# Kernel tuning notes

Hardware: AMD Instinct MI355X
Metric: run time of the kernel (lower is better)

## Reference

```python
"""One inference step of a 2-layer hybrid causal decoder trunk, for a prompt group and a sample group sharing all weights.

Layer pattern (trunk layer index l, residual stream shared by all sub-layers):
  even l: x += W_o_ab @ concat(A(h), B(h)),  h = RMSNorm(x), one combined projection h @ w_in_ab -> [qA | kA | vA | uB | vB]
          A = sliding-window (128) grouped-query attention, QK-norm, T5 relative-position bias, per-head sinks
          B = chunked (128) gMLP spatial gating: u * (W_s v + b), W_s causal 128x128 per channel group
  odd l:  x += W_o_c @ (RMSNorm_head(HGRN2(q, f, i)) * sigmoid(g)),  one combined projection -> [q | f | i | g]
  every l: x += SwiGLU(RMSNorm(x))

Inputs:
  x_prompt   (BATCH, SEQ, D_MODEL)            positions 0..SEQ-1
  x_sample   (DEC_BATCH, DEC_SEQ, D_MODEL)    positions PAST_LEN..PAST_LEN+DEC_SEQ-1
  cache_k, cache_v (N_AB_LAYERS, DEC_BATCH, min(WINDOW, PAST_LEN), A_KV_HEADS, A_HEAD_DIM)
             last window rows of keys (after QK-norm) / values of mixer A
  state_hgrn (N_C_LAYERS, DEC_BATCH, C_HEADS, C_KEY_DIM, C_VAL_DIM)  HGRN2 matrix state
  followed by the weights.
Output tuple:
  y_prompt          (BATCH, SEQ, D_MODEL)
  y_sample          (DEC_BATCH, DEC_SEQ, D_MODEL)
  new_k_prompt      (N_AB_LAYERS, BATCH, min(WINDOW, SEQ), A_KV_HEADS, A_HEAD_DIM)
  new_v_prompt      (N_AB_LAYERS, BATCH, min(WINDOW, SEQ), A_KV_HEADS, A_HEAD_DIM)
  new_k_sample      (N_AB_LAYERS, DEC_BATCH, min(WINDOW, PAST_LEN), A_KV_HEADS, A_HEAD_DIM)
  new_v_sample      (N_AB_LAYERS, DEC_BATCH, min(WINDOW, PAST_LEN), A_KV_HEADS, A_HEAD_DIM)
  gmlp_v_prompt     (N_AB_LAYERS, BATCH, rows of final chunk (=128), B_WIDTH)
  gmlp_v_sample     (N_AB_LAYERS, DEC_BATCH, DEC_SEQ, B_WIDTH)   v rows of the new chunk
  state_hgrn_prompt (N_C_LAYERS, BATCH, C_HEADS, C_KEY_DIM, C_VAL_DIM)
  state_hgrn_sample (N_C_LAYERS, DEC_BATCH, C_HEADS, C_KEY_DIM, C_VAL_DIM)
"""
import math
import jax, jax.numpy as jnp
from jax import lax

D_MODEL = 1024
BATCH = 4
SEQ = 4096
DEPTH = 2
DEC_BATCH = 128
DEC_SEQ = 1
PAST_LEN = 8192

N_AB_LAYERS = (DEPTH + 1) // 2
N_C_LAYERS = DEPTH // 2
A_HEADS = 8
A_KV_HEADS = 2
A_HEAD_DIM = 64
A_GROUP = A_HEADS // A_KV_HEADS
WINDOW = 128
ATTN_SCALE = A_HEAD_DIM ** -0.5
NUM_BUCKETS = 32
MAX_DISTANCE = 128
A_Q = A_HEADS * A_HEAD_DIM
A_KV = A_KV_HEADS * A_HEAD_DIM
B_GROUPS = 8
B_GROUP_DIM = 64
B_WIDTH = B_GROUPS * B_GROUP_DIM
B_CHUNK = 128
AB_IN = A_Q + 2 * A_KV + 2 * B_WIDTH
AB_MIX = A_Q + B_WIDTH
C_HEADS = 8
C_KEY_DIM = 128
C_VAL_DIM = D_MODEL // C_HEADS
C_F = C_HEADS * C_KEY_DIM
C_V = C_HEADS * C_VAL_DIM
C_IN = 2 * C_F + 2 * C_V
C_CHUNK = 32
D_FF = ((8 * D_MODEL + 767) // 768) * 256
EPS = 1e-6


def _rms(x, g):
    xf = x.astype(jnp.float32)
    y = xf * lax.rsqrt(jnp.mean(xf * xf, axis=-1, keepdims=True) + EPS)
    return (y * g.astype(jnp.float32)).astype(x.dtype)


def _layernorm(x, g, b):
    xf = x.astype(jnp.float32)
    xc = xf - jnp.mean(xf, axis=-1, keepdims=True)
    y = xc * lax.rsqrt(jnp.mean(xc * xc, axis=-1, keepdims=True) + EPS)
    return (y * g.astype(jnp.float32) + b.astype(jnp.float32)).astype(x.dtype)


def _t5_bucket(dist):
    max_exact = NUM_BUCKETS // 2
    d = jnp.maximum(dist, 0)
    dl = jnp.maximum(d, 1).astype(jnp.float32)
    large = max_exact + (jnp.log(dl / max_exact) / math.log(MAX_DISTANCE / max_exact)
                         * (NUM_BUCKETS - max_exact)).astype(jnp.int32)
    large = jnp.minimum(large, NUM_BUCKETS - 1)
    return jnp.where(d < max_exact, d, large)


def _band_bias(dist, ok, rel_bias):
    ok = ok & (dist >= 0) & (dist < WINDOW)
    tab = rel_bias.astype(jnp.float32)[_t5_bucket(dist)]
    tab = jnp.moveaxis(tab, -1, -3)
    b = jnp.where(ok[..., None, :, :], tab, -jnp.inf)
    return b.reshape(b.shape[:-3] + (A_KV_HEADS, A_GROUP) + b.shape[-2:])


def _sink_attend(q, k, v, bias, sink):
    s = jnp.einsum('...qhgd,...khd->...hgqk', q, k, preferred_element_type=jnp.float32) * ATTN_SCALE + bias
    sk = jnp.broadcast_to(sink.astype(jnp.float32).reshape(A_KV_HEADS, A_GROUP, 1, 1), s.shape[:-1] + (1,))
    p = jax.nn.softmax(jnp.concatenate([s, sk], axis=-1), axis=-1)[..., :-1]
    return jnp.einsum('...hgqk,...khd->...qhgd', p.astype(v.dtype), v)


def _ab_project(h, w_in, q_norm, k_norm):
    bn, L = h.shape[:2]
    z = h @ w_in
    q, k, v, zu, zv = jnp.split(z, [A_Q, A_Q + A_KV, A_Q + 2 * A_KV, A_Q + 2 * A_KV + B_WIDTH], axis=-1)
    q = _rms(q.reshape(bn, L, A_HEADS, A_HEAD_DIM), q_norm)
    k = _rms(k.reshape(bn, L, A_KV_HEADS, A_HEAD_DIM), k_norm)
    v = v.reshape(bn, L, A_KV_HEADS, A_HEAD_DIM)
    return q, k, v, zu, zv


def _swa_prompt(q, k, v, rel_bias, sink):
    bn, L = q.shape[:2]
    nb = L // WINDOW
    qb = q.reshape(bn, nb, WINDOW, A_KV_HEADS, A_GROUP, A_HEAD_DIM)

    def band(x):
        xp = jnp.pad(x, ((0, 0), (WINDOW, 0), (0, 0), (0, 0))).reshape(bn, nb + 1, WINDOW, A_KV_HEADS, A_HEAD_DIM)
        return jnp.concatenate([xp[:, :-1], xp[:, 1:]], axis=2)

    qi = jnp.arange(WINDOW)
    kj = jnp.arange(2 * WINDOW)
    dist = qi[:, None] + WINDOW - kj[None, :]
    kpos = jnp.arange(nb)[:, None] * WINDOW - WINDOW + kj[None, :]
    bias = _band_bias(dist, (kpos >= 0)[:, None, :], rel_bias)
    o = _sink_attend(qb, band(k), band(v), bias, sink)
    return o.reshape(bn, L, A_Q)


def _swa_step(q, k_new, v_new, cache_k, cache_v, rel_bias, sink):
    bn, L = q.shape[:2]
    wb = cache_k.shape[1]
    k_all = jnp.concatenate([cache_k.astype(k_new.dtype), k_new], axis=1)
    v_all = jnp.concatenate([cache_v.astype(v_new.dtype), v_new], axis=1)
    qpos = PAST_LEN + jnp.arange(L)
    kpos = PAST_LEN - wb + jnp.arange(wb + L)
    bias = _band_bias(qpos[:, None] - kpos[None, :], (kpos >= 0)[None, :], rel_bias)
    o = _sink_attend(q.reshape(bn, L, A_KV_HEADS, A_GROUP, A_HEAD_DIM), k_all, v_all, bias, sink)
    return o.reshape(bn, L, A_Q), k_all[:, L:], v_all[:, L:]


def _chunk_gmlp(zu, zv, ln_g, ln_b, w_s, b_s):
    bn, L = zu.shape[:2]
    u = jax.nn.gelu(zu, approximate=False)
    v = _layernorm(jax.nn.gelu(zv, approximate=False), ln_g, ln_b)
    nc = -(-L // B_CHUNK)
    pad = nc * B_CHUNK - L
    vp = jnp.pad(v, ((0, 0), (0, pad), (0, 0))).reshape(bn, nc, B_CHUNK, B_GROUPS, B_GROUP_DIM)
    w = jnp.where(jnp.tril(jnp.ones((B_CHUNK, B_CHUNK), bool)), w_s, 0.0).astype(v.dtype)
    s = jnp.einsum('gts,bcsgd->bctgd', w, vp) + b_s.T.astype(v.dtype)[:, :, None]
    s = s.reshape(bn, nc * B_CHUNK, B_WIDTH)[:, :L]
    open_start = ((L - 1) // B_CHUNK) * B_CHUNK
    return u * s, v[:, open_start:]


def _hgrn2_scan(q, fl, i, lb, s0):
    bn, L = q.shape[:2]
    f = lb + (1.0 - lb) * jax.nn.sigmoid(fl.astype(jnp.float32))
    g = jnp.log(f)
    kk = 1.0 - f
    c = min(C_CHUNK, L)
    nc = -(-L // c)
    pad = nc * c - L

    def chunks(x):
        x = jnp.pad(x.astype(jnp.float32), ((0, 0), (0, pad), (0, 0), (0, 0)))
        return x.reshape(bn, nc, c, x.shape[2], x.shape[3]).transpose(1, 0, 3, 2, 4)

    mask = jnp.tril(jnp.ones((c, c), bool))[:, :, None]

    def step(S, xs):
        qc, kc, vc, gc = xs
        b = jnp.cumsum(gc, axis=2)
        o = jnp.einsum('bhtd,bhde->bhte', qc * jnp.exp(b), S)
        decay = jnp.exp(jnp.where(mask, b[:, :, :, None, :] - b[:, :, None, :, :], -jnp.inf))
        att = jnp.einsum('bhtd,bhsd,bhtsd->bhts', qc, kc, decay)
        o = o + jnp.einsum('bhts,bhse->bhte', att, vc)
        b_last = b[:, :, -1:, :]
        S = jnp.exp(b_last[:, :, 0, :])[..., None] * S + jnp.einsum('bhsd,bhse->bhde', kc * jnp.exp(b_last - b), vc)
        return S, o

    S, o = lax.scan(step, s0.astype(jnp.float32), (chunks(q), chunks(kk), chunks(i), chunks(g)))
    o = o.transpose(1, 0, 3, 2, 4).reshape(bn, nc * c, q.shape[2], i.shape[3])[:, :L]
    return o, S


def _hgrn_mixer(h, w_in, lb_l, out_norm, w_out, s0):
    bn, L = h.shape[:2]
    z = h @ w_in
    q, fl, i, gt = jnp.split(z, [C_F, 2 * C_F, 2 * C_F + C_V], axis=-1)
    o, S = _hgrn2_scan(q.reshape(bn, L, C_HEADS, C_KEY_DIM), fl.reshape(bn, L, C_HEADS, C_KEY_DIM),
                       i.reshape(bn, L, C_HEADS, C_VAL_DIM), lb_l.reshape(C_HEADS, C_KEY_DIM), s0)
    o = _rms(o.astype(h.dtype), out_norm) * jax.nn.sigmoid(gt).reshape(bn, L, C_HEADS, C_VAL_DIM)
    return o.reshape(bn, L, C_V) @ w_out, S


def _ffn(x, g, w_gate, w_up, w_down):
    h = _rms(x, g)
    return x + (jax.nn.silu(h @ w_gate) * (h @ w_up)) @ w_down


def setup_inputs(seed: int = 0) -> dict:
    key = jax.random.key(seed)
    ks = jax.random.split(key, 24)

    def nrm(k, shape, scale):
        return scale * jax.random.normal(k, shape, jnp.float32)

    wbuf = min(WINDOW, PAST_LEN)
    return {
        'x_prompt': nrm(ks[0], (BATCH, SEQ, D_MODEL), 1.0),
        'x_sample': nrm(ks[1], (DEC_BATCH, DEC_SEQ, D_MODEL), 1.0),
        'cache_k': nrm(ks[2], (N_AB_LAYERS, DEC_BATCH, wbuf, A_KV_HEADS, A_HEAD_DIM), 1.0),
        'cache_v': nrm(ks[3], (N_AB_LAYERS, DEC_BATCH, wbuf, A_KV_HEADS, A_HEAD_DIM), 1.0),
        'state_hgrn': nrm(ks[4], (N_C_LAYERS, DEC_BATCH, C_HEADS, C_KEY_DIM, C_VAL_DIM), 0.5),
        'norm_mix': 1.0 + nrm(ks[5], (DEPTH, D_MODEL), 0.05),
        'norm_ffn': 1.0 + nrm(ks[6], (DEPTH, D_MODEL), 0.05),
        'w_in_ab': nrm(ks[7], (N_AB_LAYERS, D_MODEL, AB_IN), D_MODEL ** -0.5),
        'w_out_ab': nrm(ks[8], (N_AB_LAYERS, AB_MIX, D_MODEL), AB_MIX ** -0.5),
        'q_norm': 1.0 + nrm(ks[9], (N_AB_LAYERS, A_HEAD_DIM), 0.05),
        'k_norm': 1.0 + nrm(ks[10], (N_AB_LAYERS, A_HEAD_DIM), 0.05),
        'attn_sink': nrm(ks[11], (N_AB_LAYERS, A_HEADS), 0.5),
        'rel_bias': nrm(ks[12], (NUM_BUCKETS, A_HEADS), 0.5),
        'gmlp_ln_g': 1.0 + nrm(ks[13], (N_AB_LAYERS, B_WIDTH), 0.05),
        'gmlp_ln_b': nrm(ks[14], (N_AB_LAYERS, B_WIDTH), 0.02),
        'gmlp_w_s': nrm(ks[15], (N_AB_LAYERS, B_GROUPS, B_CHUNK, B_CHUNK), B_CHUNK ** -0.5),
        'gmlp_b_s': 1.0 + nrm(ks[16], (N_AB_LAYERS, B_GROUPS, B_CHUNK), 0.1),
        'w_in_c': nrm(ks[17], (N_C_LAYERS, D_MODEL, C_IN), D_MODEL ** -0.5),
        'c_lower_bounds': nrm(ks[18], (DEPTH, C_F), 0.1),
        'c_out_norm': 1.0 + nrm(ks[19], (N_C_LAYERS, C_VAL_DIM), 0.05),
        'w_out_c': nrm(ks[20], (N_C_LAYERS, C_V, D_MODEL), C_V ** -0.5),
        'w_gate': nrm(ks[21], (DEPTH, D_MODEL, D_FF), D_MODEL ** -0.5),
        'w_up': nrm(ks[22], (DEPTH, D_MODEL, D_FF), D_MODEL ** -0.5),
        'w_down': nrm(ks[23], (DEPTH, D_FF, D_MODEL), D_FF ** -0.5),
    }


def reference(x_prompt, x_sample, cache_k, cache_v, state_hgrn,
              norm_mix, norm_ffn, w_in_ab, w_out_ab, q_norm, k_norm, attn_sink, rel_bias,
              gmlp_ln_g, gmlp_ln_b, gmlp_w_s, gmlp_b_s,
              w_in_c, c_lower_bounds, c_out_norm, w_out_c,
              w_gate, w_up, w_down):
    lb = jax.nn.softmax(c_lower_bounds.astype(jnp.float32), axis=0)
    lb = jnp.cumsum(lb, axis=0) - lb[0:1]

    xp, xs = x_prompt, x_sample
    kp_l, vp_l, ks_l, vs_l = [], [], [], []
    gvp_l, gvs_l, sp_l, ss_l = [], [], [], []
    for l in range(DEPTH):
        j = l // 2
        hp = _rms(xp, norm_mix[l])
        hs = _rms(xs, norm_mix[l])
        if l % 2 == 0:
            q, k, v, zu, zv = _ab_project(hp, w_in_ab[j], q_norm[j], k_norm[j])
            a = _swa_prompt(q, k, v, rel_bias, attn_sink[j])
            b, gv = _chunk_gmlp(zu, zv, gmlp_ln_g[j], gmlp_ln_b[j], gmlp_w_s[j], gmlp_b_s[j])
            xp = xp + jnp.concatenate([a, b], axis=-1) @ w_out_ab[j]
            nwin = min(WINDOW, k.shape[1])
            kp_l.append(k[:, -nwin:])
            vp_l.append(v[:, -nwin:])
            gvp_l.append(gv)
            q, k, v, zu, zv = _ab_project(hs, w_in_ab[j], q_norm[j], k_norm[j])
            a, kw, vw = _swa_step(q, k, v, cache_k[j], cache_v[j], rel_bias, attn_sink[j])
            b, gv = _chunk_gmlp(zu, zv, gmlp_ln_g[j], gmlp_ln_b[j], gmlp_w_s[j], gmlp_b_s[j])
            xs = xs + jnp.concatenate([a, b], axis=-1) @ w_out_ab[j]
            ks_l.append(kw)
            vs_l.append(vw)
            gvs_l.append(gv)
        else:
            s0 = jnp.zeros((xp.shape[0], C_HEADS, C_KEY_DIM, C_VAL_DIM), jnp.float32)
            o, s = _hgrn_mixer(hp, w_in_c[j], lb[l], c_out_norm[j], w_out_c[j], s0)
            xp = xp + o
            sp_l.append(s.astype(xp.dtype))
            o, s = _hgrn_mixer(hs, w_in_c[j], lb[l], c_out_norm[j], w_out_c[j], state_hgrn[j])
            xs = xs + o
            ss_l.append(s.astype(state_hgrn.dtype))
        xp = _ffn(xp, norm_ffn[l], w_gate[l], w_up[l], w_down[l])
        xs = _ffn(xs, norm_ffn[l], w_gate[l], w_up[l], w_down[l])

    new_k_prompt = jnp.stack(kp_l)
    new_v_prompt = jnp.stack(vp_l)
    new_k_sample = jnp.stack(ks_l)
    new_v_sample = jnp.stack(vs_l)
    gmlp_v_prompt = jnp.stack(gvp_l)
    gmlp_v_sample = jnp.stack(gvs_l)
    state_hgrn_prompt = jnp.stack(sp_l)
    state_hgrn_sample = jnp.stack(ss_l)
    return (xp, xs, new_k_prompt, new_v_prompt, new_k_sample, new_v_sample,
            gmlp_v_prompt, gmlp_v_sample, state_hgrn_prompt, state_hgrn_sample)
```

## Files before the change

kernel.hip:

```cpp
#include <hip/hip_runtime.h>
#include <math.h>
#include <stdint.h>
#include <cstdio>

#define LAS __attribute__((address_space(3)))
typedef unsigned short bf16_t;
typedef short bf16x8 __attribute__((ext_vector_type(8)));
typedef float f32x4 __attribute__((ext_vector_type(4)));
typedef float f32x2 __attribute__((ext_vector_type(2)));
typedef unsigned u32x4 __attribute__((ext_vector_type(4)));
typedef unsigned u32x2 __attribute__((ext_vector_type(2)));

namespace fk {
constexpr int DM = 1024, SEQ = 4096, NBATCH = 4, DEC = 128;
constexpr int MP = NBATCH * SEQ, MTOT = MP + DEC, MPAD = 16640;
constexpr int N_INAB = 1792, FF = 2816, N_GU = 2 * FF, N_INC = 4096;
constexpr float EPS = 1e-6f;
constexpr float LOG2E = 1.4426950408889634f;
#ifndef NSEG_
#define NSEG_ 8
#endif
constexpr int NSEG = NSEG_, SEGLEN = SEQ / NSEG, CH = 32;

constexpr size_t MiB = 1u << 20;
constexpr size_t WS_CTL = 0, CTL_BYTES = MiB;
constexpr size_t SZ_INAB = (size_t)N_INAB * DM * 2, SZ_SQ = (size_t)DM * DM * 2, SZ_GU = (size_t)N_GU * DM * 2, SZ_DN = (size_t)DM * FF * 2, SZ_INC = (size_t)N_INC * DM * 2;
constexpr size_t WS_W_INAB = 1 * MiB, WS_W_OUTAB = WS_W_INAB + SZ_INAB, WS_W_GU0 = WS_W_OUTAB + SZ_SQ, WS_W_DN0 = WS_W_GU0 + SZ_GU;
constexpr size_t WS_W_INC = WS_W_DN0 + SZ_DN, WS_W_OUTC = WS_W_INC + SZ_INC, WS_W_GU1 = WS_W_OUTC + SZ_SQ, WS_W_DN1 = WS_W_GU1 + SZ_GU;
constexpr size_t WS_WTRIL = WS_W_DN1 + SZ_DN;
constexpr size_t WS_SMALL = 50 * MiB;
constexpr size_t WS_SS = WS_SMALL;
constexpr size_t WS_LNS = WS_SS + (size_t)MPAD * 16 * 4;
constexpr size_t WS_BIAS2 = WS_LNS + (size_t)MPAD * 16 * 4;
constexpr size_t WS_LBT = WS_BIAS2 + 8 * 128 * 4;
constexpr size_t WS_ATOT = WS_LBT + 1024 * 4;
constexpr size_t WS_A = 53 * MiB;
constexpr size_t A_BYTES = (size_t)MPAD * DM * 2;
constexpr size_t WS_B = WS_A + A_BYTES;
constexpr size_t WS_END = WS_B + 5 * A_BYTES;
static_assert(WS_WTRIL + 8 * 128 * 128 * 2 <= WS_SMALL && WS_ATOT + 256 * 128 * 4 <= WS_A && WS_END <= 256 * MiB, "ws map");
constexpr size_t WS_SLOC = WS_W_INAB;
static_assert(WS_SLOC + (size_t)256 * 128 * 128 * 4 <= WS_W_INC, "sloc overlay");
constexpr size_t B_Q0 = 0, B_K0 = B_Q0 + (size_t)MPAD * 512 * 2, B_V0 = B_K0 + (size_t)MPAD * 128 * 2, B_U0 = B_V0 + (size_t)MPAD * 128 * 2, B_GV0 = B_U0 + (size_t)MPAD * 512 * 2;
constexpr size_t B_XB = 0, B_HID = A_BYTES;
static_assert(B_GV0 + (size_t)MPAD * 512 * 2 <= 5 * A_BYTES && B_HID + (size_t)MPAD * FF * 2 <= 5 * A_BYTES, "B map");
constexpr int CW_BAR = 4096;

constexpr int RING_BYTES = 131072, MISC_OFF = RING_BYTES + 320, LDS_BYTES = 147456;

typedef __bf16 bf16x2_t __attribute__((ext_vector_type(2)));
__device__ __forceinline__ unsigned cvt_pk_bf16(float lo, float hi) { const f32x2 v = {lo, hi}; const bf16x2_t b = __builtin_convertvector(v, bf16x2_t); return __builtin_bit_cast(unsigned, b); }
__device__ __forceinline__ bf16_t f2bf(float f) { return (bf16_t)(cvt_pk_bf16(f, 0.f) & 0xffffu); }
__device__ __forceinline__ float bf2f(unsigned u) { return __uint_as_float(u << 16); }
__device__ __forceinline__ float bflo(unsigned w) { return __uint_as_float(w << 16); }
__device__ __forceinline__ float bfhi(unsigned w) { return __uint_as_float(w & 0xffff0000u); }
__device__ __forceinline__ unsigned short f2h(float f) { _Float16 h = (_Float16)f; return __builtin_bit_cast(unsigned short, h); }
__device__ __forceinline__ float h2f(unsigned short u) { return (float)__builtin_bit_cast(_Float16, u); }
__device__ __forceinline__ float ex2(float x) { return __builtin_amdgcn_exp2f(x); }
__device__ __forceinline__ float sigm(float x) { return __builtin_amdgcn_rcpf(1.f + ex2(-x * LOG2E)); }
__device__ __forceinline__ float wsum(float v) {
#pragma unroll
    for (int o = 1; o < 64; o <<= 1) v += __shfl_xor(v, o);
    return v;
}
__device__ __forceinline__ float wmax(float v) {
#pragma unroll
    for (int o = 1; o < 64; o <<= 1) v = fmaxf(v, __shfl_xor(v, o));
    return v;
}
__device__ __forceinline__ f32x2 gelu_pk(f32x2 v) {
    const f32x2 av = __builtin_elementwise_abs(v), d = av * 0.2316418882f + 1.0f;
    f32x2 t; t.x = __builtin_amdgcn_rcpf(d.x); t.y = __builtin_amdgcn_rcpf(d.y);
    f32x2 q = t * 0.5307027145f + (-0.7265760135f); q = q * t + 0.7107068705f; q = q * t + (-0.142248368f); q = q * t + 0.127414796f; q = q * t;
    const f32x2 s = (v * v) * (-0.72134752044f);
    f32x2 e; e.x = ex2(s.x); e.y = ex2(s.y);
    const f32x2 m = v * (q * e), r = v - m;
    f32x2 o; o.x = v.x < 0.f ? m.x : r.x; o.y = v.y < 0.f ? m.y : r.y; return o;
}
__device__ __forceinline__ f32x4 gelu4(f32x4 v) { f32x2 a = gelu_pk((f32x2){v[0], v[1]}), b = gelu_pk((f32x2){v[2], v[3]}); return (f32x4){a.x, a.y, b.x, b.y}; }
__device__ __forceinline__ u32x4 pack8(f32x4 a, f32x4 b) { u32x4 w; w.x = cvt_pk_bf16(a[0], a[1]); w.y = cvt_pk_bf16(a[2], a[3]); w.z = cvt_pk_bf16(b[0], b[1]); w.w = cvt_pk_bf16(b[2], b[3]); return w; }
__device__ __forceinline__ u32x2 pack4(f32x4 a) { u32x2 w; w.x = cvt_pk_bf16(a[0], a[1]); w.y = cvt_pk_bf16(a[2], a[3]); return w; }
__device__ __forceinline__ f32x4 mfma16(bf16x8 a, bf16x8 b, f32x4 c) { return __builtin_amdgcn_mfma_f32_16x16x32_bf16(a, b, c, 0, 0, 0); }

__device__ __constant__ int T5B[128] = {0, 1, 2, 3, 4, 5, 6, 7, 8, 9, 10, 11, 12, 13, 14, 15, 16, 16, 16, 17, 17, 18, 18, 18, 19, 19, 19, 20, 20, 20, 20, 21, 21, 21, 21, 22, 22, 22, 22, 22, 23, 23, 23, 23, 23, 23, 24, 24, 24, 24, 24, 24, 25, 25, 25, 25, 25, 25, 25, 26, 26, 26, 26, 26, 26, 26, 26, 27, 27, 27, 27, 27, 27, 27, 27, 27, 27, 28, 28, 28, 28, 28, 28, 28, 28, 28, 28, 29, 29, 29, 29, 29, 29, 29, 29, 29, 29, 29, 29, 30, 30, 30, 30, 30, 30, 30, 30, 30, 30, 30, 30, 30, 30, 31, 31, 31, 31, 31, 31, 31, 31, 31, 31, 31, 31, 31, 31, 31};

#define XB_TMO      128
#define XB_XCNT(j)  (256  + 64 * (j))
#define XB_XSUB(j)  (1280 + 64 * (j))
#define XB_XGEN(j)  (2304 + 64 * (j))
#define XB_TOP      3328
#define XB_TOPGEN   3392
#define XCD_BAR_WORDS 3456
#define XB_SPIN_CAP (1u << 18)
__device__ __forceinline__ unsigned xb_ld(unsigned* p)              { return __hip_atomic_load(p, __ATOMIC_RELAXED, __HIP_MEMORY_SCOPE_AGENT); }
__device__ __forceinline__ unsigned xb_add(unsigned* p, unsigned v) { return __hip_atomic_fetch_add(p, v, __ATOMIC_RELAXED, __HIP_MEMORY_SCOPE_AGENT); }
__device__ __forceinline__ unsigned xb_xcc_id() { return (unsigned)__builtin_amdgcn_s_getreg((3 << 11) | 20) & 0xFu; }
#define XB_SPIN(cond, bar) do { unsigned _sp = 0; while (cond) { __builtin_amdgcn_s_sleep(1); \
    if ((++_sp & 255u) == 0u) { if (xb_ld(&(bar)[XB_TMO])) break; if (_sp > XB_SPIN_CAP) { atomicAdd(&(bar)[XB_TMO], 1u); break; } } } } while (0)
struct XcdBarrier { unsigned* bar; unsigned x; volatile LAS unsigned* st; };
__device__ __forceinline__ XcdBarrier xcd_barrier_post(unsigned* bar, volatile LAS unsigned* st) {
    XcdBarrier b; b.bar = bar; b.x = xb_xcc_id(); b.st = st;
    if (threadIdx.x == 0) (void)xb_add(&bar[XB_XCNT(b.x)], 1u);
    return b;
}
__device__ __forceinline__ void xcd_barrier_complete(unsigned* bar, unsigned x, unsigned& nloc, unsigned& nx) {
    const unsigned G = gridDim.x * gridDim.y * gridDim.z;
    unsigned sum, cnt, mine, sp = 0u;
    for (;;) {
        sum = 0u; cnt = 0u; mine = 0u;
#pragma unroll
        for (unsigned j = 0; j < 16; ++j) { const unsigned c = xb_ld(&bar[XB_XCNT(j)]); sum += c; cnt += (c > 0u) ? 1u : 0u; mine = (j == x) ? c : mine; }
        if (sum == G) break;
        __builtin_amdgcn_s_sleep(1);
        if ((++sp & 255u) == 0u) { if (xb_ld(&bar[XB_TMO])) break; if (sp > XB_SPIN_CAP) { atomicAdd(&bar[XB_TMO], 1u); break; } }
    }
    nloc = mine > 0u ? mine : 1u; nx = cnt > 0u ? cnt : 1u;
}
__device__ __forceinline__ void xcd_barrier(const XcdBarrier& b) {
    asm volatile("s_waitcnt vmcnt(0)" ::: "memory");
    __syncthreads();
    if (threadIdx.x == 0) {
        unsigned* bar = b.bar;
        __builtin_amdgcn_s_waitcnt(0);
        unsigned nloc = b.st[0], nx = b.st[1];
        if (nloc == 0u) { xcd_barrier_complete(bar, b.x, nloc, nx); b.st[0] = nloc; b.st[1] = nx; }
        const unsigned old = xb_add(&bar[XB_XSUB(b.x)], 1u);
        const unsigned gen = old / nloc;
        if (old + 1u == (gen + 1u) * nloc) {
            __builtin_amdgcn_fence(__ATOMIC_RELEASE, "agent");
            asm volatile("s_waitcnt vmcnt(0)" ::: "memory");
            const unsigned og = xb_add(&bar[XB_TOP], 1u);
            const unsigned tg = og / nx;
            if (og + 1u == (tg + 1u) * nx) xb_add(&bar[XB_TOPGEN], 1u);
            else XB_SPIN(xb_ld(&bar[XB_TOPGEN]) == tg, bar);
            __builtin_amdgcn_fence(__ATOMIC_ACQUIRE, "agent");
            xb_add(&bar[XB_XGEN(b.x)], 1u);
            asm volatile("s_waitcnt vmcnt(0)" ::: "memory");
        } else {
            XB_SPIN(xb_ld(&bar[XB_XGEN(b.x)]) == gen, bar);
            __builtin_amdgcn_fence(__ATOMIC_ACQUIRE, "agent");
            asm volatile("s_waitcnt vmcnt(0)" ::: "memory");
        }
    }
    __syncthreads();
}

constexpr int BM = 256, BK = 64, HALF = 128, HTB = HALF * BK * 2, NXCD = 8, WGM = 8;
__host__ __device__ __forceinline__ int lds_byte(int r, int c) { const int st = (r >> 4) * 2 + (c >> 5), rr = r & 15, cc = c & 31, ob = rr * 64 + cc * 2; return st * 1024 + (ob ^ (((ob >> 9) & 1) << 5)); }
__host__ __device__ __forceinline__ void stage_rc(int b, int& R, int& C) { const int st = b / 1024, sb = b % 1024, swz = sb ^ (((sb >> 9) & 1) << 5); R = (st >> 1) * 16 + swz / 64; C = (st & 1) * 32 + (swz % 64) / 2; }
struct Unit { int pm, pn; };
struct Gemm { const bf16_t* A; const bf16_t* Bt; int M, N, K; };
struct StaticOrder {
    int nM, nN, nwg, G, c;
    __device__ void init(int M, int N, int G_, int c_) { nM = M / BM; nN = N / BM; nwg = nM * nN; G = G_; c = c_; }
    __device__ bool next(int i, Unit& u) const {
        const long L = (long)i * G + c; if (L >= nwg) return false;
        int wgid = (int)L; { const int q = nwg / NXCD, r = nwg % NXCD, xcd = wgid % NXCD, off = wgid / NXCD; wgid = (xcd < r ? xcd * (q + 1) : r * (q + 1) + (xcd - r) * q) + off; }
        const int nig = WGM * nN, gid = wgid / nig, fm = gid * WGM, gsz = (nM - fm) < WGM ? (nM - fm) : WGM;
        u.pm = fm + ((wgid % nig) % gsz); u.pn = (wgid % nig) / gsz; return true;
    }
};

template <class Epi, bool ALIGN_EPI>
__device__ __forceinline__ void gemm_phase(LAS unsigned char* lds, const Gemm g, const StaticOrder& S, const Epi& E) {
    const int tid = threadIdx.x, wid = __builtin_amdgcn_readfirstlane(tid >> 6), lane = tid & 63, wr = wid >> 2, wc = wid & 3, fr = lane & 15, fq = lane >> 4;
    const int K = g.K, nt = K / BK;
    unsigned voff[2];
#pragma unroll
    for (int i = 0; i < 2; ++i) { int R, C; stage_rc(tid * 16 + i * 8192, R, C); voff[i] = (unsigned)(R * K + C) * 2u; }
    const size_t kstep = (size_t)(BK * 2);
    const size_t hstep = (size_t)HALF * K * 2;
    const size_t tstep = 2 * hstep;
    const unsigned ldsw = (unsigned)wid * 1024u;
    const int aoff = lds_byte(wr * 64 + fr, fq * 8), boff = lds_byte(wc * 32 + fr, fq * 8);
#define PG8_SA(b, h) (((b) * 2 + (h)) * HTB)
#define PG8_SB(b, h) ((4 + (b) * 2 + (h)) * HTB)
#define PG8_STAGE(bufoff, gbase) do { _Pragma("unroll") for (int _i = 0; _i < 2; ++_i) \
        __builtin_amdgcn_global_load_lds((const unsigned*)((const char*)(gbase) + voff[_i]), (LAS unsigned*)(lds + (bufoff) + ldsw + _i * 8192), 16, 0, 0); } while (0)
#define PG8_LDA(dst, b, h) do { _Pragma("unroll") for (int m = 0; m < 4; ++m) _Pragma("unroll") for (int k = 0; k < 2; ++k) dst[m][k] = *(const LAS bf16x8*)(lds + PG8_SA(b, h) + aoff + m * 2048 + k * 1024); } while (0)
#define PG8_LDB(dst, b, h) do { _Pragma("unroll") for (int n = 0; n < 2; ++n) _Pragma("unroll") for (int k = 0; k < 2; ++k) dst[n][k] = *(const LAS bf16x8*)(lds + PG8_SB(b, h) + boff + n * 2048 + k * 1024); } while (0)
#define PG8_MMA(ai, bj, At, Bt) do { __builtin_amdgcn_s_setprio(1); _Pragma("unroll") for (int m = 0; m < 4; ++m) _Pragma("unroll") for (int n = 0; n < 2; ++n) _Pragma("unroll") for (int k = 0; k < 2; ++k) \
        acc[ai][bj][m][n] = __builtin_amdgcn_mfma_f32_16x16x32_bf16(Bt[n][k], At[m][k], acc[ai][bj][m][n], 0, 0, 0); __builtin_amdgcn_s_setprio(0); } while (0)
#define PG8_WAIT_V(n) asm volatile("s_waitcnt vmcnt(" #n ")" ::: "memory")
#define PG8_WAIT_L(n) asm volatile("s_waitcnt lgkmcnt(" #n ")" ::: "memory")
#define PG8_BAR __builtin_amdgcn_s_barrier()
#define PG8_SCHED __builtin_amdgcn_sched_barrier(0)
    Unit cur, nxt; int ui = 0;
    if (!S.next(0, cur)) return;
    f32x4 acc[2][2][4][2];
#pragma unroll
    for (int a = 0; a < 2; ++a)
#pragma unroll
        for (int b = 0; b < 2; ++b)
#pragma unroll
            for (int m = 0; m < 4; ++m)
#pragma unroll
                for (int n = 0; n < 2; ++n) acc[a][b][m][n] = (f32x4){0.f, 0.f, 0.f, 0.f};
    bf16x8 At[4][2], B0[2][2], B1[2][2];
    const char* cA = (const char*)g.A + (size_t)cur.pm * tstep; const char* cB = (const char*)g.Bt + (size_t)cur.pn * tstep;
    PG8_STAGE(PG8_SB(0, 0), cB); PG8_STAGE(PG8_SB(0, 1), cB + hstep); PG8_STAGE(PG8_SA(0, 0), cA); PG8_STAGE(PG8_SA(0, 1), cA + hstep);
    if (wr == 1) PG8_BAR;
    PG8_WAIT_V(2); PG8_BAR;
    PG8_STAGE(PG8_SB(1, 0), cB + kstep); PG8_STAGE(PG8_SA(1, 0), cA + kstep); PG8_STAGE(PG8_SB(1, 1), cB + hstep + kstep);
    PG8_WAIT_V(6); PG8_BAR;
    for (;;) {
        const bool has_next = S.next(ui + 1, nxt);
        const char* nA = has_next ? (const char*)g.A + (size_t)nxt.pm * tstep : cA; const char* nB = has_next ? (const char*)g.Bt + (size_t)nxt.pn * tstep : cB;
        for (int t = 0; t < nt; t += 2) {
            const bool last = (t == nt - 2);
            const char* a1 = cA + (size_t)(t + 1) * kstep;
            const char* a2 = last ? nA : cA + (size_t)(t + 2) * kstep; const char* b2 = last ? nB : cB + (size_t)(t + 2) * kstep;
            const char* a3 = a2 + kstep; const char* b3 = b2 + kstep;
            PG8_LDB(B0, 0, 0); PG8_LDB(B1, 0, 1); PG8_SCHED; PG8_LDA(At, 0, 0); PG8_STAGE(PG8_SA(1, 1), a1 + hstep);
            PG8_WAIT_V(8); PG8_WAIT_L(0); PG8_BAR; PG8_MMA(0, 0, At, B0); PG8_MMA(0, 1, At, B1); PG8_BAR; PG8_SCHED;
            PG8_LDA(At, 0, 1); PG8_STAGE(PG8_SB(0, 0), b2); PG8_STAGE(PG8_SB(0, 1), b2 + hstep); PG8_STAGE(PG8_SA(0, 0), a2);
            PG8_WAIT_V(8); PG8_WAIT_L(0); PG8_BAR; PG8_MMA(1, 0, At, B0); PG8_MMA(1, 1, At, B1); PG8_BAR; PG8_SCHED;
            PG8_LDB(B0, 1, 0); PG8_LDB(B1, 1, 1); PG8_SCHED; PG8_LDA(At, 1, 0); PG8_STAGE(PG8_SA(0, 1), a2 + hstep);
            PG8_WAIT_V(8); PG8_WAIT_L(0); PG8_BAR; PG8_MMA(0, 0, At, B0); PG8_MMA(0, 1, At, B1); PG8_BAR; PG8_SCHED;
            PG8_LDA(At, 1, 1); PG8_STAGE(PG8_SB(1, 0), b3); PG8_STAGE(PG8_SB(1, 1), b3 + hstep); PG8_STAGE(PG8_SA(1, 0), a3);
            PG8_WAIT_V(8); PG8_WAIT_L(0); PG8_BAR; PG8_MMA(1, 0, At, B0); PG8_MMA(1, 1, At, B1); PG8_BAR; PG8_SCHED;
        }
        if constexpr (ALIGN_EPI) { if (wr == 0) PG8_BAR; }
        E(acc, cur, wr, wc, fr, fq);
        if (!has_next) break;
#pragma unroll
        for (int a = 0; a < 2; ++a)
#pragma unroll
            for (int b = 0; b < 2; ++b)
#pragma unroll
                for (int m = 0; m < 4; ++m)
#pragma unroll
                    for (int n = 0; n < 2; ++n) acc[a][b][m][n] = (f32x4){0.f, 0.f, 0.f, 0.f};
        cur = nxt; cA = nA; cB = nB; ++ui;
        if constexpr (ALIGN_EPI) { if (wr == 1) PG8_BAR; }
    }
    PG8_WAIT_V(0);
    if constexpr (!ALIGN_EPI) { if (wr == 0) PG8_BAR; }
    PG8_BAR;
#undef PG8_SA
#undef PG8_SB
#undef PG8_STAGE
#undef PG8_LDA
#undef PG8_LDB
#undef PG8_MMA
#undef PG8_WAIT_V
#undef PG8_WAIT_L
#undef PG8_BAR
#undef PG8_SCHED
}
}
namespace fk {
struct Args {
    const float* in[24]; float* out; unsigned char* ws_; int ph_lo, ph_hi;
    __device__ __forceinline__ const float* x_prompt() const { return in[0]; }
    __device__ __forceinline__ const float* x_sample() const { return in[1]; }
    __device__ __forceinline__ const float* cache_k() const { return in[2]; }
    __device__ __forceinline__ const float* cache_v() const { return in[3]; }
    __device__ __forceinline__ const float* state_hgrn() const { return in[4]; }
    __device__ __forceinline__ const float* norm_mix() const { return in[5]; }
    __device__ __forceinline__ const float* norm_ffn() const { return in[6]; }
    __device__ __forceinline__ const float* w_in_ab() const { return in[7]; }
    __device__ __forceinline__ const float* w_out_ab() const { return in[8]; }
    __device__ __forceinline__ const float* q_norm() const { return in[9]; }
    __device__ __forceinline__ const float* k_norm() const { return in[10]; }
    __device__ __forceinline__ const float* attn_sink() const { return in[11]; }
    __device__ __forceinline__ const float* rel_bias() const { return in[12]; }
    __device__ __forceinline__ const float* gmlp_ln_g() const { return in[13]; }
    __device__ __forceinline__ const float* gmlp_ln_b() const { return in[14]; }
    __device__ __forceinline__ const float* gmlp_w_s() const { return in[15]; }
    __device__ __forceinline__ const float* gmlp_b_s() const { return in[16]; }
    __device__ __forceinline__ const float* w_in_c() const { return in[17]; }
    __device__ __forceinline__ const float* c_lb() const { return in[18]; }
    __device__ __forceinline__ const float* c_out_norm() const { return in[19]; }
    __device__ __forceinline__ const float* w_out_c() const { return in[20]; }
    __device__ __forceinline__ const float* w_gate() const { return in[21]; }
    __device__ __forceinline__ const float* w_up() const { return in[22]; }
    __device__ __forceinline__ const float* w_down() const { return in[23]; }
    __device__ __forceinline__ unsigned char* ws() const { return ws_; }
    __device__ __forceinline__ float* X() const { return out; }
    __device__ __forceinline__ float* nkp() const { return out + (size_t)MTOT * DM; }
    __device__ __forceinline__ float* nvp() const { return nkp() + 4 * 128 * 128; }
    __device__ __forceinline__ float* nks() const { return nvp() + 4 * 128 * 128; }
    __device__ __forceinline__ float* nvs() const { return nks() + (size_t)128 * 128 * 128; }
    __device__ __forceinline__ float* gvp() const { return nvs() + (size_t)128 * 128 * 128; }
    __device__ __forceinline__ float* gvs() const { return gvp() + 4 * 128 * 512; }
    __device__ __forceinline__ float* stp() const { return gvs() + 128 * 512; }
    __device__ __forceinline__ float* sts() const { return stp() + (size_t)4 * 8 * 16384; }
};

__device__ __forceinline__ int slot_col(int map, int np, int& which) {
    const int pn = np >> 8, s = np & 255, bj = s >> 7, wc = (s >> 5) & 3, n = (s >> 4) & 1, fq = (s >> 2) & 3, e = s & 3;
    which = 0;
    if (map == 0) return 256 * pn + 64 * wc + 32 * bj + 8 * fq + 4 * n + e;
    if (map == 1) return 256 * pn + 128 * bj + 32 * wc + 8 * fq + 4 * n + e;
    which = n; return 128 * pn + 32 * wc + 8 * fq + 4 * bj + e;
}
__device__ __forceinline__ void wconv_item(LAS unsigned char* lds, const float* w_s0, const float* w_s1, const int w_srcN, const float* w_gs, bf16_t* w_dst, const int w_K, const int w_map, int item) {
    const int tid = threadIdx.x, lane = tid & 63, wv = tid >> 6;
    const int nkt = w_K / 64, nt = item / nkt, kt = item % nkt, n0 = nt * 64, k0 = kt * 64;
    LAS bf16_t* T = (LAS bf16_t*)lds;
    int which; const int col = slot_col(w_map, n0 + lane, which);
    const float* src = which ? w_s1 : w_s0;
#pragma unroll
    for (int j = 0; j < 8; ++j) {
        const int k = k0 + wv * 8 + j;
        float v = src[(size_t)k * w_srcN + col];
        if (w_gs) v *= w_gs[k];
        T[lane * 66 + wv * 8 + j] = f2bf(v);
    }
    __syncthreads();
    {
        const int row = tid >> 3, ch = tid & 7;
        const LAS unsigned* p = (const LAS unsigned*)(T + row * 66 + ch * 8);
        u32x4 o; o.x = p[0]; o.y = p[1]; o.z = p[2]; o.w = p[3];
        *(u32x4*)(w_dst + (size_t)(n0 + row) * w_K + k0 + ch * 8) = o;
    }
    __syncthreads();
}
__device__ __forceinline__ void p0_prologue(const Args& P, LAS unsigned char* lds) {
    const int tid = threadIdx.x, lane = tid & 63, wv = tid >> 6, blk = blockIdx.x, G = gridDim.x;
    unsigned char* ws = P.ws();
    int base = 0;
#define WCONV(S0, S1, SRCN, GS, DST, KK, NSL, MAP) do { const int nit_ = ((NSL) / 64) * ((KK) / 64); \
        for (int i_ = (blk - base % G + G) % G; i_ < nit_; i_ += G) wconv_item(lds, S0, S1, SRCN, GS, (bf16_t*)(ws + (DST)), KK, MAP, i_); base += nit_; } while (0)
    WCONV(P.w_in_ab(), nullptr, N_INAB, P.norm_mix(), WS_W_INAB, DM, N_INAB, 0);
    WCONV(P.w_out_ab(), nullptr, DM, nullptr, WS_W_OUTAB, DM, DM, 1);
    WCONV(P.w_gate(), P.w_up(), FF, P.norm_ffn(), WS_W_GU0, DM, N_GU, 2);
    WCONV(P.w_down(), nullptr, DM, nullptr, WS_W_DN0, FF, DM, 1);
    WCONV(P.w_in_c(), nullptr, N_INC, P.norm_mix() + DM, WS_W_INC, DM, N_INC, 1);
    WCONV(P.w_out_c(), nullptr, DM, nullptr, WS_W_OUTC, DM, DM, 1);
    WCONV(P.w_gate() + (size_t)DM * FF, P.w_up() + (size_t)DM * FF, FF, P.norm_ffn() + DM, WS_W_GU1, DM, N_GU, 2);
    WCONV(P.w_down() + (size_t)FF * DM, nullptr, DM, nullptr, WS_W_DN1, FF, DM, 1);
#undef WCONV
    bf16_t* XB = (bf16_t*)(ws + WS_A);
    float* SS = (float*)(ws + WS_SS);
    for (int row = blk * 8 + wv; row < MTOT; row += G * 8) {
        const float* xr = (row < MP) ? P.x_prompt() + (size_t)row * DM : P.x_sample() + (size_t)(row - MP) * DM;
        float s = 0.f;
#pragma unroll
        for (int j = 0; j < 4; ++j) {
            const f32x4 v = *(const f32x4*)(xr + 4 * lane + 256 * j);
            s += (v[0] * v[0] + v[1] * v[1]) + (v[2] * v[2] + v[3] * v[3]);
            *(u32x2*)(XB + (size_t)row * DM + 4 * lane + 256 * j) = pack4(v);
        }
        s = wsum(s);
        if (lane < 16) SS[(size_t)row * 16 + lane] = (lane == 0) ? s : 0.f;
    }
    if (blk == 0) {
        float* B2 = (float*)(ws + WS_BIAS2);
        for (int i = tid; i < 8 * 128; i += 512) { const int h = i >> 7, d = i & 127; B2[i] = P.rel_bias()[T5B[d] * 8 + h] * LOG2E; }
        float* LBT = (float*)(ws + WS_LBT);
        for (int i = tid; i < 1024; i += 512) { const float c0 = P.c_lb()[i], c1 = P.c_lb()[1024 + i]; LBT[i] = 1.f / (1.f + expf(c0 - c1)); }
    }
    if (blk >= 1 && blk < 9) {
        const int g = blk - 1; bf16_t* WT = (bf16_t*)(ws + WS_WTRIL) + (size_t)g * 128 * 128; const float* wsrc = P.gmlp_w_s() + (size_t)g * 128 * 128;
        for (int i = tid; i < 128 * 128; i += 512) { const int t = i >> 7, s = i & 127; WT[i] = (s <= t) ? f2bf(wsrc[i]) : (bf16_t)0; }
    }
}

__device__ __forceinline__ float row_rinv(const float* SS, int row) {
    const f32x4* p = (const f32x4*)(SS + (size_t)row * 16);
    const f32x4 a = p[0], b = p[1], c = p[2], d = p[3];
    const float s = ((a[0] + a[1]) + (a[2] + a[3])) + ((b[0] + b[1]) + (b[2] + b[3])) + ((c[0] + c[1]) + (c[2] + c[3])) + ((d[0] + d[1]) + (d[2] + d[3]));
    return rsqrtf(s * (1.f / DM) + EPS);
}
__device__ __forceinline__ float sum4(f32x4 v) { return (v[0] + v[1]) + (v[2] + v[3]); }
__device__ __forceinline__ float sumsq4(f32x4 v) { return (v[0] * v[0] + v[1] * v[1]) + (v[2] * v[2] + v[3] * v[3]); }

struct EpiInAb {
    const float* SS; bf16_t *Q, *K, *V, *U, *GV; float* LNS; const float *qn, *kn; float *nkp, *nvp, *nks, *nvs;
    __device__ __forceinline__ void operator()(const f32x4 (&acc)[2][2][4][2], const Unit& u, int wr, int wc, int fr, int fq) const {
        const int pn = u.pn;
#pragma unroll
        for (int ai = 0; ai < 2; ++ai)
#pragma unroll
            for (int m = 0; m < 4; ++m) {
                const int row = u.pm * BM + ai * HALF + wr * 64 + m * 16 + fr;
                if (row >= MTOT) continue;
                const float rinv = row_rinv(SS, row);
                f32x4 v[2][2];
#pragma unroll
                for (int bj = 0; bj < 2; ++bj)
#pragma unroll
                    for (int n = 0; n < 2; ++n) v[bj][n] = acc[ai][bj][m][n] * rinv;
                const int d0 = 8 * fq;
                if (pn < 2 || (pn == 2 && wc < 2)) {
                    float ss = (sumsq4(v[0][0]) + sumsq4(v[0][1])) + (sumsq4(v[1][0]) + sumsq4(v[1][1]));
                    ss += __shfl_xor(ss, 16); ss += __shfl_xor(ss, 32);
                    const float r = rsqrtf(ss * (1.f / 64.f) + EPS);
                    const bool isq = pn < 2;
                    const float* nw = isq ? qn : kn;
                    const float sc = isq ? r * (0.125f * LOG2E) : r;
                    bf16_t* dst = isq ? Q + (size_t)row * 512 + (4 * pn + wc) * 64 : K + (size_t)row * 128 + wc * 64;
                    float* fo = nullptr;
                    if (!isq) {
                        if ((u.pm & 15) == 15 && ai == 1) { const int b = u.pm >> 4, i = row - (b * SEQ + SEQ - 128); fo = nkp + ((size_t)(b * 128 + i) * 2 + wc) * 64; }
                        if (u.pm == 64) { const int b = row - MP; fo = nks + ((size_t)(b * 128 + 127) * 2 + wc) * 64; }
                    }
#pragma unroll
                    for (int bj = 0; bj < 2; ++bj) {
                        const f32x4 w0 = *(const f32x4*)(nw + 32 * bj + d0), w1 = *(const f32x4*)(nw + 32 * bj + d0 + 4);
                        const f32x4 o0 = v[bj][0] * w0 * sc, o1 = v[bj][1] * w1 * sc;
                        *(u32x4*)(dst + 32 * bj + d0) = pack8(o0, o1);
                        if (fo) { *(f32x4*)(fo + 32 * bj + d0) = o0; *(f32x4*)(fo + 32 * bj + d0 + 4) = o1; }
                    }
                } else if (pn == 2) {
                    const int kvh = wc - 2;
                    bf16_t* dst = V + (size_t)row * 128 + kvh * 64;
                    float* fo = nullptr;
                    if ((u.pm & 15) == 15 && ai == 1) { const int b = u.pm >> 4, i = row - (b * SEQ + SEQ - 128); fo = nvp + ((size_t)(b * 128 + i) * 2 + kvh) * 64; }
                    if (u.pm == 64) { const int b = row - MP; fo = nvs + ((size_t)(b * 128 + 127) * 2 + kvh) * 64; }
#pragma unroll
                    for (int bj = 0; bj < 2; ++bj) {
                        *(u32x4*)(dst + 32 * bj + d0) = pack8(v[bj][0], v[bj][1]);
                        if (fo) { *(f32x4*)(fo + 32 * bj + d0) = v[bj][0]; *(f32x4*)(fo + 32 * bj + d0 + 4) = v[bj][1]; }
                    }
                } else if (pn < 5) {
                    bf16_t* dst = U + (size_t)row * 512 + (pn - 3) * 256 + wc * 64;
#pragma unroll
                    for (int bj = 0; bj < 2; ++bj) *(u32x4*)(dst + 32 * bj + d0) = pack8(gelu4(v[bj][0]), gelu4(v[bj][1]));
                } else {
                    bf16_t* dst = GV + (size_t)row * 512 + (pn - 5) * 256 + wc * 64;
                    float s1 = 0.f, s2 = 0.f;
#pragma unroll
                    for (int bj = 0; bj < 2; ++bj) {
                        const f32x4 g0 = gelu4(v[bj][0]), g1 = gelu4(v[bj][1]);
                        s1 += sum4(g0) + sum4(g1); s2 += sumsq4(g0) + sumsq4(g1);
                        *(u32x4*)(dst + 32 * bj + d0) = pack8(g0, g1);
                    }
                    s1 += __shfl_xor(s1, 16); s1 += __shfl_xor(s1, 32);
                    s2 += __shfl_xor(s2, 16); s2 += __shfl_xor(s2, 32);
                    if (fq == 0) *(f32x2*)(LNS + (size_t)row * 16 + ((pn - 5) * 4 + wc) * 2) = (f32x2){s1, s2};
                }
            }
    }
};

struct EpiRes {
    const float* xin_p; const float* xin_s;
    float* X; bf16_t* XB; float* SS;
    __device__ __forceinline__ void operator()(const f32x4 (&acc)[2][2][4][2], const Unit& u, int wr, int wc, int fr, int fq) const {
#pragma unroll
        for (int ai = 0; ai < 2; ++ai)
#pragma unroll
            for (int m = 0; m < 4; ++m) {
                const int row = u.pm * BM + ai * HALF + wr * 64 + m * 16 + fr;
                if (row >= MTOT) continue;
                const float* src = xin_p ? ((row < MP) ? xin_p + (size_t)row * DM : xin_s + (size_t)(row - MP) * DM) : X + (size_t)row * DM;
                float ss = 0.f;
#pragma unroll
                for (int bj = 0; bj < 2; ++bj) {
                    const int c0 = u.pn * BM + bj * HALF + wc * 32 + 8 * fq;
                    const f32x4 o0 = *(const f32x4*)(src + c0) + acc[ai][bj][m][0], o1 = *(const f32x4*)(src + c0 + 4) + acc[ai][bj][m][1];
                    *(f32x4*)(X + (size_t)row * DM + c0) = o0; *(f32x4*)(X + (size_t)row * DM + c0 + 4) = o1;
                    if (XB) { *(u32x4*)(XB + (size_t)row * DM + c0) = pack8(o0, o1); ss += sumsq4(o0) + sumsq4(o1); }
                }
                if (SS) {
                    ss += __shfl_xor(ss, 16); ss += __shfl_xor(ss, 32);
                    if (fq == 0) SS[(size_t)row * 16 + u.pn * 4 + wc] = ss;
                }
            }
    }
};

struct EpiGU {
    const float* SS; bf16_t* HID;
    __device__ __forceinline__ void operator()(const f32x4 (&acc)[2][2][4][2], const Unit& u, int wr, int wc, int fr, int fq) const {
#pragma unroll
        for (int ai = 0; ai < 2; ++ai)
#pragma unroll
            for (int m = 0; m < 4; ++m) {
                const int row = u.pm * BM + ai * HALF + wr * 64 + m * 16 + fr;
                if (row >= MTOT) continue;
                const float rinv = row_rinv(SS, row);
                f32x4 h[2];
#pragma unroll
                for (int bj = 0; bj < 2; ++bj) {
                    const f32x4 g = acc[ai][bj][m][0] * rinv, up = acc[ai][bj][m][1] * rinv;
#pragma unroll
                    for (int e = 0; e < 4; ++e) h[bj][e] = g[e] * sigm(g[e]) * up[e];
                }
                *(u32x4*)(HID + (size_t)row * FF + u.pn * 128 + wc * 32 + 8 * fq) = pack8(h[0], h[1]);
            }
    }
};

struct EpiInC {
    const float* SS; const float* LBT; bf16_t *Q1, *K1, *I1, *SG1; unsigned short* LF;
    __device__ __forceinline__ void operator()(const f32x4 (&acc)[2][2][4][2], const Unit& u, int wr, int wc, int fr, int fq) const {
        const int type = u.pn >> 2, cb = (u.pn & 3) * 256;
#pragma unroll
        for (int ai = 0; ai < 2; ++ai)
#pragma unroll
            for (int m = 0; m < 4; ++m) {
                const int row = u.pm * BM + ai * HALF + wr * 64 + m * 16 + fr;
                if (row >= MTOT) continue;
                const float rinv = row_rinv(SS, row);
#pragma unroll
                for (int bj = 0; bj < 2; ++bj) {
                    const int c0 = cb + bj * HALF + wc * 32 + 8 * fq;
                    const f32x4 v0 = acc[ai][bj][m][0] * rinv, v1 = acc[ai][bj][m][1] * rinv;
                    const size_t off = (size_t)row * DM + c0;
                    if (type == 0) *(u32x4*)(Q1 + off) = pack8(v0, v1);
                    else if (type == 2) *(u32x4*)(I1 + off) = pack8(v0, v1);
                    else if (type == 3) {
                        f32x4 s0, s1;
#pragma unroll
                        for (int e = 0; e < 4; ++e) { s0[e] = sigm(v0[e]); s1[e] = sigm(v1[e]); }
                        *(u32x4*)(SG1 + off) = pack8(s0, s1);
                    } else {
                        const f32x4 l0 = *(const f32x4*)(LBT + c0), l1 = *(const f32x4*)(LBT + c0 + 4);
                        f32x4 k0, k1; u32x4 lw;
                        float lf[8];
#pragma unroll
                        for (int e = 0; e < 4; ++e) {
                            const float f0 = l0[e] + (1.f - l0[e]) * sigm(v0[e]), f1 = l1[e] + (1.f - l1[e]) * sigm(v1[e]);
                            k0[e] = 1.f - f0; k1[e] = 1.f - f1; lf[e] = __builtin_amdgcn_logf(f0); lf[4 + e] = __builtin_amdgcn_logf(f1);
                        }
                        lw.x = (unsigned)f2h(lf[0]) | ((unsigned)f2h(lf[1]) << 16); lw.y = (unsigned)f2h(lf[2]) | ((unsigned)f2h(lf[3]) << 16);
                        lw.z = (unsigned)f2h(lf[4]) | ((unsigned)f2h(lf[5]) << 16); lw.w = (unsigned)f2h(lf[6]) | ((unsigned)f2h(lf[7]) << 16);
                        *(u32x4*)(K1 + off) = pack8(k0, k1);
                        *(u32x4*)(LF + off) = lw;
                    }
                }
            }
    }
};
}
namespace fk {
__device__ __forceinline__ void attn_prompt_unit(const Args& P, LAS unsigned char* lds, int b, int qb, int kvh) {
    const int tid = threadIdx.x, lane = tid & 63, w = __builtin_amdgcn_readfirstlane(tid >> 6), li = lane & 15, gq = lane >> 4;
    unsigned char* ws = P.ws();
    const bf16_t* Q = (const bf16_t*)(ws + WS_B + B_Q0); const bf16_t* K = (const bf16_t*)(ws + WS_B + B_K0); const bf16_t* V = (const bf16_t*)(ws + WS_B + B_V0);
    bf16_t* MIX = (bf16_t*)(ws + WS_A);
    LAS bf16_t* KS = (LAS bf16_t*)lds;
    LAS bf16_t* VT = (LAS bf16_t*)(lds + 36864);
    LAS float* B2 = (LAS float*)(lds + 36864 + 33280);
    LAS float* SK = B2 + 512;
    const int rowbase = b * SEQ + qb * 128 - 128;
#pragma unroll
    for (int i = 0; i < 4; ++i) {
        const int p = tid + 512 * i, j = p >> 3, ch = p & 7;
        u32x4 kv4 = (u32x4){0u, 0u, 0u, 0u}, vv4 = (u32x4){0u, 0u, 0u, 0u};
        if (qb > 0 || j >= 128) {
            kv4 = *(const u32x4*)(K + (size_t)(rowbase + j) * 128 + kvh * 64 + ch * 8);
            vv4 = *(const u32x4*)(V + (size_t)(rowbase + j) * 128 + kvh * 64 + ch * 8);
        }
        *(LAS u32x4*)(KS + j * 72 + ch * 8) = kv4;
        LAS bf16_t* vt = VT + (ch * 8) * 260 + j;
        vt[0 * 260] = (bf16_t)(vv4.x & 0xffffu); vt[1 * 260] = (bf16_t)(vv4.x >> 16);
        vt[2 * 260] = (bf16_t)(vv4.y & 0xffffu); vt[3 * 260] = (bf16_t)(vv4.y >> 16);
        vt[4 * 260] = (bf16_t)(vv4.z & 0xffffu); vt[5 * 260] = (bf16_t)(vv4.z >> 16);
        vt[6 * 260] = (bf16_t)(vv4.w & 0xffffu); vt[7 * 260] = (bf16_t)(vv4.w >> 16);
    }
    { const float* B2g = (const float*)(ws + WS_BIAS2); B2[tid] = B2g[(4 * kvh + (tid >> 7)) * 128 + (tid & 127)]; if (tid < 4) SK[tid] = P.attn_sink()[4 * kvh + tid] * LOG2E; }
    __syncthreads();
    const int g = w >> 1, h = 4 * kvh + g;
    const float sk2 = SK[g];
    for (int a4 = 0; a4 < 4; ++a4) {
        const int a = 4 * (w & 1) + a4;
        const size_t qrow = (size_t)b * SEQ + qb * 128 + 16 * a + li;
        bf16x8 qf[2];
#pragma unroll
        for (int ks = 0; ks < 2; ++ks) qf[ks] = *(const bf16x8*)(Q + qrow * 512 + h * 64 + 32 * ks + 8 * gq);
        const int sb0 = 2 * (a >> 1);
        f32x4 st[10];
#pragma unroll
        for (int i = 0; i < 10; ++i) {
            st[i] = (f32x4){0.f, 0.f, 0.f, 0.f};
#pragma unroll
            for (int ks = 0; ks < 2; ++ks) {
                const bf16x8 kf = *(const LAS bf16x8*)(KS + (16 * (sb0 + i) + li) * 72 + 32 * ks + 8 * gq);
                st[i] = mfma16(kf, qf[ks], st[i]);
            }
        }
        const int iq = 16 * a + li;
        float mx = -INFINITY;
#pragma unroll
        for (int i = 0; i < 10; ++i)
#pragma unroll
            for (int r = 0; r < 4; ++r) {
                const int s = 16 * (sb0 + i) + 4 * gq + r, dist = iq + 128 - s;
                const bool valid = ((unsigned)dist < 128u) && (qb > 0 || s >= 128);
                const float val = valid ? st[i][r] + B2[g * 128 + (dist & 127)] : -INFINITY;
                st[i][r] = val; mx = fmaxf(mx, val);
            }
        mx = fmaxf(mx, __shfl_xor(mx, 16)); mx = fmaxf(mx, __shfl_xor(mx, 32)); mx = fmaxf(mx, sk2);
        float l = 0.f;
#pragma unroll
        for (int i = 0; i < 10; ++i)
#pragma unroll
            for (int r = 0; r < 4; ++r) { const float p = ex2(st[i][r] - mx); st[i][r] = p; l += p; }
        l += __shfl_xor(l, 16); l += __shfl_xor(l, 32); l += ex2(sk2 - mx);
        f32x4 ot[4];
#pragma unroll
        for (int db = 0; db < 4; ++db) ot[db] = (f32x4){0.f, 0.f, 0.f, 0.f};
#pragma unroll
        for (int t = 0; t < 5; ++t) {
            const u32x4 pw = pack8(st[2 * t], st[2 * t + 1]);
            const bf16x8 pf = __builtin_bit_cast(bf16x8, pw);
#pragma unroll
            for (int db = 0; db < 4; ++db) {
                const LAS bf16_t* vp = VT + (16 * db + li) * 260 + 16 * (sb0 + 2 * t) + 4 * gq;
                const u32x2 lo = *(const LAS u32x2*)vp, hi = *(const LAS u32x2*)(vp + 16);
                const u32x4 vw = (u32x4){lo.x, lo.y, hi.x, hi.y};
                ot[db] = mfma16(__builtin_bit_cast(bf16x8, vw), pf, ot[db]);
            }
        }
        const float inv = 1.f / l;
#pragma unroll
        for (int db = 0; db < 4; ++db) *(u32x2*)(MIX + qrow * DM + h * 64 + 16 * db + 4 * gq) = pack4(ot[db] * inv);
    }
    __syncthreads();
}

__device__ __forceinline__ void gmlp_unit(const Args& P, LAS unsigned char* lds, int b, int chunk, int ghalf) {
    const int tid = threadIdx.x, lane = tid & 63, w = __builtin_amdgcn_readfirstlane(tid >> 6), li = lane & 15, gq = lane >> 4;
    unsigned char* ws = P.ws();
    const bf16_t* U = (const bf16_t*)(ws + WS_B + B_U0); const bf16_t* GV = (const bf16_t*)(ws + WS_B + B_GV0);
    const float* LNS = (const float*)(ws + WS_LNS); const bf16_t* WT = (const bf16_t*)(ws + WS_WTRIL);
    bf16_t* MIX = (bf16_t*)(ws + WS_A);
    LAS float* STAT = (LAS float*)lds;
    const int gi = w >> 1, grp = 4 * ghalf + gi;
    LAS bf16_t* VTg = (LAS bf16_t*)(lds + 1024 + gi * 17408);
    const int r0 = b * SEQ + chunk * 128;
    if (tid < 128) {
        const float* p = LNS + (size_t)(r0 + tid) * 16;
        float s1 = 0.f, s2 = 0.f;
#pragma unroll
        for (int q = 0; q < 8; ++q) { s1 += p[2 * q]; s2 += p[2 * q + 1]; }
        const float mean = s1 * (1.f / 512.f), var = fmaxf(s2 * (1.f / 512.f) - mean * mean, 0.f);
        STAT[2 * tid] = mean; STAT[2 * tid + 1] = rsqrtf(var + EPS);
    }
    __syncthreads();
    const bool lastc = (chunk == SEQ / 128 - 1);
#pragma unroll 2
    for (int i = 0; i < 8; ++i) {
        const int p = (w & 1) * 512 + lane + 64 * i, s = p >> 3, ch = p & 7;
        const u32x4 gw = *(const u32x4*)(GV + (size_t)(r0 + s) * 512 + grp * 64 + ch * 8);
        const float mean = STAT[2 * s], rstd = STAT[2 * s + 1];
        const f32x4 g0 = *(const f32x4*)(P.gmlp_ln_g() + grp * 64 + ch * 8), g1 = *(const f32x4*)(P.gmlp_ln_g() + grp * 64 + ch * 8 + 4);
        const f32x4 b0 = *(const f32x4*)(P.gmlp_ln_b() + grp * 64 + ch * 8), b1 = *(const f32x4*)(P.gmlp_ln_b() + grp * 64 + ch * 8 + 4);
        f32x4 v0, v1;
        v0[0] = (bflo(gw.x) - mean) * rstd * g0[0] + b0[0]; v0[1] = (bfhi(gw.x) - mean) * rstd * g0[1] + b0[1];
        v0[2] = (bflo(gw.y) - mean) * rstd * g0[2] + b0[2]; v0[3] = (bfhi(gw.y) - mean) * rstd * g0[3] + b0[3];
        v1[0] = (bflo(gw.z) - mean) * rstd * g1[0] + b1[0]; v1[1] = (bfhi(gw.z) - mean) * rstd * g1[1] + b1[1];
        v1[2] = (bflo(gw.w) - mean) * rstd * g1[2] + b1[2]; v1[3] = (bfhi(gw.w) - mean) * rstd * g1[3] + b1[3];
        LAS bf16_t* vt = VTg + (ch * 8) * 136 + s;
#pragma unroll
        for (int e = 0; e < 4; ++e) { vt[e * 136] = f2bf(v0[e]); vt[(4 + e) * 136] = f2bf(v1[e]); }
        if (lastc) { float* o = P.gvp() + ((size_t)(b * 128 + s) * 512) + grp * 64 + ch * 8; *(f32x4*)o = v0; *(f32x4*)(o + 4) = v1; }
    }
    __syncthreads();
    for (int tb = 0; tb < 8; ++tb) {
        const int nks = (tb >> 1) + 1;
        f32x4 acc[2] = {(f32x4){0.f, 0.f, 0.f, 0.f}, (f32x4){0.f, 0.f, 0.f, 0.f}};
        for (int ks = 0; ks < nks; ++ks) {
            const bf16x8 wf = *(const bf16x8*)(WT + ((size_t)grp * 128 + 16 * tb + li) * 128 + 32 * ks + 8 * gq);
#pragma unroll
            for (int ci = 0; ci < 2; ++ci) {
                const int cbk = 2 * (w & 1) + ci;
                const bf16x8 vf = *(const LAS bf16x8*)(VTg + (16 * cbk + li) * 136 + 32 * ks + 8 * gq);
                acc[ci] = mfma16(vf, wf, acc[ci]);
            }
        }
        const int t = 16 * tb + li;
        const float bias = P.gmlp_b_s()[grp * 128 + t];
#pragma unroll
        for (int ci = 0; ci < 2; ++ci) {
            const int cbk = 2 * (w & 1) + ci, c = grp * 64 + 16 * cbk + 4 * gq;
            const u32x2 uw = *(const u32x2*)(U + (size_t)(r0 + t) * 512 + c);
            f32x4 o; o[0] = bflo(uw.x) * (acc[ci][0] + bias); o[1] = bfhi(uw.x) * (acc[ci][1] + bias); o[2] = bflo(uw.y) * (acc[ci][2] + bias); o[3] = bfhi(uw.y) * (acc[ci][3] + bias);
            *(u32x2*)(MIX + (size_t)(r0 + t) * DM + 512 + c) = pack4(o);
        }
    }
    __syncthreads();
}

__device__ __forceinline__ void attn_sample_wave(const Args& P, LAS float* scr  , int b, int kvh) {
    const int lane = threadIdx.x & 63;
    unsigned char* ws = P.ws();
    const bf16_t* Q = (const bf16_t*)(ws + WS_B + B_Q0); bf16_t* MIX = (bf16_t*)(ws + WS_A); const float* B2g = (const float*)(ws + WS_BIAS2);
    LAS float* qs = scr; LAS float* ps = scr + 256;
    const size_t row = (size_t)MP + b;
#pragma unroll
    for (int hh = 0; hh < 4; ++hh) qs[hh * 64 + lane] = bf2f(Q[row * 512 + (4 * kvh + hh) * 64 + lane]);
    float sc[2][4];
#pragma unroll
    for (int i = 0; i < 2; ++i) {
        const int a = lane + 64 * i;
        const float* kp = (a < 127) ? P.cache_k() + ((size_t)(b * 128 + a + 1) * 2 + kvh) * 64 : P.nks() + ((size_t)(b * 128 + 127) * 2 + kvh) * 64;
        float* ko = P.nks() + ((size_t)(b * 128 + (a < 127 ? a : 127)) * 2 + kvh) * 64;
        float d0 = 0.f, d1 = 0.f, d2 = 0.f, d3 = 0.f;
#pragma unroll 4
        for (int c = 0; c < 16; ++c) {
            const f32x4 k4 = *(const f32x4*)(kp + 4 * c);
            if (a < 127) *(f32x4*)(ko + 4 * c) = k4;
            const f32x4 q0 = *(const LAS f32x4*)(qs + 4 * c), q1 = *(const LAS f32x4*)(qs + 64 + 4 * c), q2 = *(const LAS f32x4*)(qs + 128 + 4 * c), q3 = *(const LAS f32x4*)(qs + 192 + 4 * c);
            d0 += (q0[0] * k4[0] + q0[1] * k4[1]) + (q0[2] * k4[2] + q0[3] * k4[3]);
            d1 += (q1[0] * k4[0] + q1[1] * k4[1]) + (q1[2] * k4[2] + q1[3] * k4[3]);
            d2 += (q2[0] * k4[0] + q2[1] * k4[1]) + (q2[2] * k4[2] + q2[3] * k4[3]);
            d3 += (q3[0] * k4[0] + q3[1] * k4[1]) + (q3[2] * k4[2] + q3[3] * k4[3]);
        }
        const float* bb = B2g + (4 * kvh) * 128 + (127 - a);
        sc[i][0] = d0 + bb[0]; sc[i][1] = d1 + bb[128]; sc[i][2] = d2 + bb[256]; sc[i][3] = d3 + bb[384];
        asm volatile("" ::: "memory");
    }
    float linv[4];
#pragma unroll
    for (int hh = 0; hh < 4; ++hh) {
        const float sk2 = P.attn_sink()[4 * kvh + hh] * LOG2E;
        const float mx = fmaxf(wmax(fmaxf(sc[0][hh], sc[1][hh])), sk2);
        const float p0 = ex2(sc[0][hh] - mx), p1 = ex2(sc[1][hh] - mx);
        const float l = wsum(p0 + p1) + ex2(sk2 - mx);
        linv[hh] = 1.f / l;
        ps[hh * 128 + lane] = p0; ps[hh * 128 + 64 + lane] = p1;
    }
    float o[4] = {0.f, 0.f, 0.f, 0.f};
#pragma unroll 8
    for (int a = 0; a < 128; ++a) {
        const float vv = (a < 127) ? P.cache_v()[((size_t)(b * 128 + a + 1) * 2 + kvh) * 64 + lane] : P.nvs()[((size_t)(b * 128 + 127) * 2 + kvh) * 64 + lane];
        if (a < 127) P.nvs()[((size_t)(b * 128 + a) * 2 + kvh) * 64 + lane] = vv;
#pragma unroll
        for (int hh = 0; hh < 4; ++hh) o[hh] += ps[hh * 128 + a] * vv;
    }
#pragma unroll
    for (int hh = 0; hh < 4; ++hh) MIX[row * DM + (4 * kvh + hh) * 64 + lane] = f2bf(o[hh] * linv[hh]);
}
__device__ __forceinline__ void attn_sample_block(const Args& P, LAS unsigned char* lds, int b, int kvh) {
    const int tid = threadIdx.x, lane = tid & 63, w = __builtin_amdgcn_readfirstlane(tid >> 6);
    unsigned char* ws = P.ws();
    const bf16_t* Q = (const bf16_t*)(ws + WS_B + B_Q0); bf16_t* MIX = (bf16_t*)(ws + WS_A); const float* B2g = (const float*)(ws + WS_BIAS2);
    LAS float* qs = (LAS float*)lds;
    LAS float* SC = qs + 256;
    LAS float* OP = SC + 512;
    const size_t row = (size_t)MP + b;
    if (tid < 256) qs[tid] = bf2f(Q[row * 512 + (4 * kvh + (tid >> 6)) * 64 + (tid & 63)]);
    __syncthreads();
    {
        const int a = 16 * w + (lane >> 2), qd = lane & 3;
        const float* kp = ((a < 127) ? P.cache_k() + ((size_t)(b * 128 + a + 1) * 2 + kvh) * 64 : P.nks() + ((size_t)(b * 128 + 127) * 2 + kvh) * 64) + 16 * qd;
        f32x4 k4[4];
#pragma unroll
        for (int c = 0; c < 4; ++c) k4[c] = *(const f32x4*)(kp + 4 * c);
        if (a < 127) { float* ko = P.nks() + ((size_t)(b * 128 + a) * 2 + kvh) * 64 + 16 * qd;
#pragma unroll
            for (int c = 0; c < 4; ++c) *(f32x4*)(ko + 4 * c) = k4[c]; }
        float dsum[4];
#pragma unroll
        for (int hh = 0; hh < 4; ++hh) {
            float dd = 0.f;
#pragma unroll
            for (int c = 0; c < 4; ++c) { const f32x4 q4 = *(const LAS f32x4*)(qs + hh * 64 + 16 * qd + 4 * c); dd += (q4[0] * k4[c][0] + q4[1] * k4[c][1]) + (q4[2] * k4[c][2] + q4[3] * k4[c][3]); }
            dd += __shfl_xor(dd, 1); dd += __shfl_xor(dd, 2);
            dsum[hh] = dd;
        }
        if (qd == 0) {
#pragma unroll
            for (int hh = 0; hh < 4; ++hh) SC[hh * 128 + a] = dsum[hh] + B2g[(4 * kvh + hh) * 128 + (127 - a)];
        }
    }
    __syncthreads();
    if (w < 4) {
        const float sk2 = P.attn_sink()[4 * kvh + w] * LOG2E;
        const float s0 = SC[w * 128 + lane], s1 = SC[w * 128 + 64 + lane];
        const float mx = fmaxf(wmax(fmaxf(s0, s1)), sk2);
        const float p0 = ex2(s0 - mx), p1 = ex2(s1 - mx);
        const float inv = 1.f / (wsum(p0 + p1) + ex2(sk2 - mx));
        SC[w * 128 + lane] = p0 * inv; SC[w * 128 + 64 + lane] = p1 * inv;
    }
    __syncthreads();
    {
        float o[4] = {0.f, 0.f, 0.f, 0.f};
        float vv[16];
#pragma unroll
        for (int i = 0; i < 16; ++i) {
            const int a = 16 * w + i;
            vv[i] = (a < 127) ? P.cache_v()[((size_t)(b * 128 + a + 1) * 2 + kvh) * 64 + lane] : P.nvs()[((size_t)(b * 128 + 127) * 2 + kvh) * 64 + lane];
        }
#pragma unroll
        for (int i = 0; i < 16; ++i) {
            const int a = 16 * w + i;
            if (a < 127) P.nvs()[((size_t)(b * 128 + a) * 2 + kvh) * 64 + lane] = vv[i];
#pragma unroll
            for (int hh = 0; hh < 4; ++hh) o[hh] += SC[hh * 128 + a] * vv[i];
        }
#pragma unroll
        for (int hh = 0; hh < 4; ++hh) OP[(w * 4 + hh) * 64 + lane] = o[hh];
    }
    __syncthreads();
    if (tid < 256) {
        float o = 0.f;
#pragma unroll
        for (int ww = 0; ww < 8; ++ww) o += OP[(ww * 4 + (tid >> 6)) * 64 + (tid & 63)];
        MIX[row * DM + (4 * kvh + (tid >> 6)) * 64 + (tid & 63)] = f2bf(o);
    }
    __syncthreads();
}
__device__ __forceinline__ void gmlp_sample_wave(const Args& P, int b) {
    const int lane = threadIdx.x & 63;
    unsigned char* ws = P.ws();
    const bf16_t* U = (const bf16_t*)(ws + WS_B + B_U0); const bf16_t* GV = (const bf16_t*)(ws + WS_B + B_GV0);
    const float* LNS = (const float*)(ws + WS_LNS); bf16_t* MIX = (bf16_t*)(ws + WS_A);
    const size_t row = (size_t)MP + b;
    float s1 = 0.f, s2 = 0.f;
#pragma unroll
    for (int q = 0; q < 8; ++q) { s1 += LNS[row * 16 + 2 * q]; s2 += LNS[row * 16 + 2 * q + 1]; }
    const float mean = s1 * (1.f / 512.f), rstd = rsqrtf(fmaxf(s2 * (1.f / 512.f) - mean * mean, 0.f) + EPS);
    const int c = lane * 8, grp = c >> 6;
    const u32x4 gw = *(const u32x4*)(GV + row * 512 + c), uw = *(const u32x4*)(U + row * 512 + c);
    const float g8[8] = {bflo(gw.x), bfhi(gw.x), bflo(gw.y), bfhi(gw.y), bflo(gw.z), bfhi(gw.z), bflo(gw.w), bfhi(gw.w)};
    const float u8[8] = {bflo(uw.x), bfhi(uw.x), bflo(uw.y), bfhi(uw.y), bflo(uw.z), bfhi(uw.z), bflo(uw.w), bfhi(uw.w)};
    const float w00 = P.gmlp_w_s()[(size_t)grp * 128 * 128], bs0 = P.gmlp_b_s()[grp * 128];
    f32x4 v0, v1, o0, o1;
#pragma unroll
    for (int e = 0; e < 4; ++e) {
        v0[e] = (g8[e] - mean) * rstd * P.gmlp_ln_g()[c + e] + P.gmlp_ln_b()[c + e];
        v1[e] = (g8[4 + e] - mean) * rstd * P.gmlp_ln_g()[c + 4 + e] + P.gmlp_ln_b()[c + 4 + e];
        o0[e] = u8[e] * (w00 * v0[e] + bs0); o1[e] = u8[4 + e] * (w00 * v1[e] + bs0);
    }
    *(f32x4*)(P.gvs() + (size_t)b * 512 + c) = v0; *(f32x4*)(P.gvs() + (size_t)b * 512 + c + 4) = v1;
    *(u32x4*)(MIX + row * DM + 512 + c) = pack8(o0, o1);
}

template <bool WITH_O, int MODE = 0>
__device__ __forceinline__ void hgrn_run(const Args& P, LAS unsigned char* lds, int b, int h, int seg) {
    const int tid = threadIdx.x, lane = tid & 63, w = __builtin_amdgcn_readfirstlane(tid >> 6), li = lane & 15, gq = lane >> 4;
    unsigned char* ws = P.ws();
    const bf16_t* Q1 = (const bf16_t*)(ws + WS_B); const bf16_t* K1 = (const bf16_t*)(ws + WS_B + A_BYTES); const bf16_t* I1 = (const bf16_t*)(ws + WS_B + 2 * A_BYTES);
    const bf16_t* SG1 = (const bf16_t*)(ws + WS_B + 3 * A_BYTES); const unsigned short* LF = (const unsigned short*)(ws + WS_B + 4 * A_BYTES);
    bf16_t* MIX = (bf16_t*)(ws + WS_A);
    float* SLOC = (float*)(ws + WS_SLOC); float* ATOT = (float*)(ws + WS_ATOT);
    LAS bf16_t* QT = (LAS bf16_t*)lds; LAS bf16_t* KT = (LAS bf16_t*)(lds + 8704); LAS bf16_t* KHT = (LAS bf16_t*)(lds + 17408); LAS bf16_t* VT = (LAS bf16_t*)(lds + 27648);
    LAS bf16_t* ATT = (LAS bf16_t*)(lds + 37888); LAS bf16_t* ST = (LAS bf16_t*)(lds + 40448);
    LAS float* AC = (LAS float*)(lds + 75264); LAS float* TOT = (LAS float*)(lds + 75776); LAS float* PS = (LAS float*)(lds + 77824);
    const int d = tid & 127, rg = tid >> 7;
    const int unit = (b * 8 + h) * NSEG + seg;
    f32x4 Sacc[8];
#pragma unroll
    for (int db = 0; db < 8; ++db) Sacc[db] = (f32x4){0.f, 0.f, 0.f, 0.f};
    if (WITH_O) {
        for (int i = 0; i < (MODE == 4 ? 0 : seg); ++i) {
            const int ui = (b * 8 + h) * NSEG + i;
            const float* sl = SLOC + (size_t)ui * 16384; const float* at = ATOT + (size_t)ui * 128;
#pragma unroll
            for (int db = 0; db < 8; ++db) {
                const f32x4 a4 = *(const f32x4*)(at + 16 * db + 4 * gq);
#pragma unroll
                for (int r = 0; r < 4; ++r) Sacc[db][r] = Sacc[db][r] * a4[r] + sl[((w * 8 + db) * 4 + r) * 64 + lane];
            }
        }
#pragma unroll
        for (int db = 0; db < 8; ++db) *(LAS u32x2*)(ST + (16 * w + li) * 136 + 16 * db + 4 * gq) = pack4(Sacc[db]);
    }
    const size_t rowseg = (size_t)b * SEQ + (size_t)seg * SEGLEN;
    const size_t colq = (size_t)h * 128 + d;
    constexpr int NCH = SEGLEN / CH;
    unsigned short lfr[8], kr[8], qr[8], ir[8], sgr[8];
#pragma unroll
    for (int j = 0; j < 8; ++j) {
        const size_t off = (rowseg + 8 * rg + j) * DM + colq;
        lfr[j] = LF[off]; kr[j] = K1[off]; ir[j] = I1[off]; if (WITH_O) qr[j] = Q1[off];
    }
    const size_t ocol = (size_t)h * 128 + 16 * w + li;
    if (WITH_O) {
#pragma unroll
        for (int q = 0; q < 8; ++q) sgr[q] = SG1[(rowseg + 16 * (q >> 2) + 4 * gq + (q & 3)) * DM + ocol];
    }
    const float wn = WITH_O ? P.c_out_norm()[16 * w + li] : 0.f;
    float gsum = 0.f;
    unsigned short outp[8];
    for (int c = 0; c < NCH; ++c) {
        const size_t row0 = rowseg + (size_t)c * CH;
        float cum[8], kf[8], qf[8], sgf[8]; unsigned short iv[8];
        { float s = 0.f;
#pragma unroll
          for (int j = 0; j < 8; ++j) { s += h2f(lfr[j]); cum[j] = s; kf[j] = bf2f(kr[j]); iv[j] = ir[j]; if (WITH_O) { qf[j] = bf2f(qr[j]); sgf[j] = bf2f(sgr[j]); } } }
        { const size_t nrow = row0 + ((c + 1 < NCH) ? CH : 0);
#pragma unroll
          for (int j = 0; j < 8; ++j) {
              const size_t off2 = (nrow + 8 * rg + j) * DM + colq;
              if (MODE != 3) { lfr[j] = LF[off2]; kr[j] = K1[off2]; ir[j] = I1[off2]; if (WITH_O) qr[j] = Q1[off2]; }
          }
          if (WITH_O) {
#pragma unroll
              for (int q = 0; q < 8; ++q) if (MODE != 3) sgr[q] = SG1[(nrow + 16 * (q >> 2) + 4 * gq + (q & 3)) * DM + ocol];
              if (c > 0 && MODE != 5) {
#pragma unroll
                  for (int q = 0; q < 8; ++q) MIX[(row0 - CH + 16 * (q >> 2) + 4 * gq + (q & 3)) * DM + ocol] = outp[q];
              }
          }
        }
        TOT[rg * 128 + d] = cum[7];
        __syncthreads();
        const float t0 = TOT[d], t1 = TOT[128 + d], t2 = TOT[256 + d], t3 = TOT[384 + d];
        const float off = (rg > 0 ? t0 : 0.f) + (rg > 1 ? t1 : 0.f) + (rg > 2 ? t2 : 0.f);
        const float bc = (t0 + t1) + (t2 + t3);
#pragma unroll
        for (int j = 0; j < 8; ++j) {
            const float B = off + cum[j];
            const int t = 8 * rg + j;
            if (WITH_O) { QT[t * 136 + d] = f2bf(qf[j] * ex2(B)); KT[t * 136 + d] = f2bf(kf[j] * ex2(-B)); }
            KHT[d * 40 + t] = f2bf(kf[j] * ex2(bc - B));
            VT[d * 40 + t] = iv[j];
        }
        if (rg == 0) { AC[d] = ex2(bc); gsum += bc; }
        __syncthreads();
        f32x4 O[2];
        if (WITH_O) {
#pragma unroll
            for (int tb = 0; tb < 2; ++tb) {
                O[tb] = (f32x4){0.f, 0.f, 0.f, 0.f};
#pragma unroll
                for (int ks = 0; ks < 4; ++ks) {
                    const bf16x8 a = *(const LAS bf16x8*)(QT + (16 * tb + li) * 136 + 32 * ks + 8 * gq);
                    const bf16x8 bb = *(const LAS bf16x8*)(ST + (16 * w + li) * 136 + 32 * ks + 8 * gq);
                    O[tb] = mfma16(a, bb, O[tb]);
                }
            }
            if (w < 4) {
                const int tb = w >> 1, sb = w & 1;
                f32x4 at = (f32x4){0.f, 0.f, 0.f, 0.f};
                if (!(tb == 0 && sb == 1)) {
#pragma unroll
                    for (int ks = 0; ks < 4; ++ks) {
                        const bf16x8 a = *(const LAS bf16x8*)(QT + (16 * tb + li) * 136 + 32 * ks + 8 * gq);
                        const bf16x8 bb = *(const LAS bf16x8*)(KT + (16 * sb + li) * 136 + 32 * ks + 8 * gq);
                        at = mfma16(a, bb, at);
                    }
                }
#pragma unroll
                for (int r = 0; r < 4; ++r) {
                    const int t = 16 * tb + 4 * gq + r, s = 16 * sb + li;
                    ATT[t * 40 + s] = (s <= t) ? f2bf(at[r]) : (bf16_t)0;
                }
            }
        }
#pragma unroll
        for (int db = 0; db < 8; ++db) {
            const bf16x8 a = *(const LAS bf16x8*)(KHT + (16 * db + li) * 40 + 8 * gq);
            const bf16x8 bb = *(const LAS bf16x8*)(VT + (16 * w + li) * 40 + 8 * gq);
            const f32x4 a4 = *(const LAS f32x4*)(AC + 16 * db + 4 * gq);
            Sacc[db] = mfma16(a, bb, Sacc[db] * a4);
            if (WITH_O) *(LAS u32x2*)(ST + (16 * w + li) * 136 + 16 * db + 4 * gq) = pack4(Sacc[db]);
        }
        if (WITH_O) {
            __syncthreads();
#pragma unroll
            for (int tb = 0; tb < 2; ++tb) {
                const bf16x8 a = *(const LAS bf16x8*)(ATT + (16 * tb + li) * 40 + 8 * gq);
                const bf16x8 bb = *(const LAS bf16x8*)(VT + (16 * w + li) * 40 + 8 * gq);
                O[tb] = mfma16(a, bb, O[tb]);
#pragma unroll
                for (int r = 0; r < 4; ++r) {
                    float q2 = O[tb][r] * O[tb][r];
                    q2 += __shfl_xor(q2, 1); q2 += __shfl_xor(q2, 2); q2 += __shfl_xor(q2, 4); q2 += __shfl_xor(q2, 8);
                    PS[w * 32 + 16 * tb + 4 * gq + r] = q2;
                }
            }
            __syncthreads();
#pragma unroll
            for (int q = 0; q < 8; ++q) {
                const int t = 16 * (q >> 2) + 4 * gq + (q & 3);
                float ss = 0.f;
#pragma unroll
                for (int ww = 0; ww < 8; ++ww) ss += PS[ww * 32 + t];
                const float rinv = rsqrtf(ss * (1.f / 128.f) + EPS);
                outp[q] = f2bf(O[q >> 2][q & 3] * rinv * wn * sgf[q]);
            }
        } else {
            __syncthreads();
        }
    }
    if (WITH_O) {
#pragma unroll
        for (int q = 0; q < 8; ++q) MIX[(rowseg + (size_t)(NCH - 1) * CH + 16 * (q >> 2) + 4 * gq + (q & 3)) * DM + ocol] = outp[q];
        if (seg == NSEG - 1) {
            float* so = P.stp() + (size_t)(b * 8 + h) * 16384;
#pragma unroll
            for (int db = 0; db < 8; ++db)
#pragma unroll
                for (int r = 0; r < 4; ++r) so[(size_t)(16 * db + 4 * gq + r) * 128 + 16 * w + li] = Sacc[db][r];
        }
    } else {
        float* sl = SLOC + (size_t)unit * 16384;
#pragma unroll
        for (int db = 0; db < 8; ++db)
#pragma unroll
            for (int r = 0; r < 4; ++r) sl[((w * 8 + db) * 4 + r) * 64 + lane] = Sacc[db][r];
        if (rg == 0) ATOT[(size_t)unit * 128 + d] = ex2(gsum);
    }
    __syncthreads();
}

__device__ __forceinline__ void hgrn_sample_unit(const Args& P, LAS unsigned char* lds, int b, int h) {
    const int tid = threadIdx.x, lane = tid & 63;
    unsigned char* ws = P.ws();
    const bf16_t* Q1 = (const bf16_t*)(ws + WS_B); const bf16_t* K1 = (const bf16_t*)(ws + WS_B + A_BYTES); const bf16_t* I1 = (const bf16_t*)(ws + WS_B + 2 * A_BYTES);
    const bf16_t* SG1 = (const bf16_t*)(ws + WS_B + 3 * A_BYTES); const unsigned short* LF = (const unsigned short*)(ws + WS_B + 4 * A_BYTES);
    bf16_t* MIX = (bf16_t*)(ws + WS_A);
    LAS float* fv = (LAS float*)(lds + 81920); LAS float* kv = fv + 128; LAS float* qv = kv + 128; LAS float* iv = qv + 128; LAS float* OP = iv + 128; LAS float* RS = OP + 2048;
    const size_t row = (size_t)MP + b;
    if (tid < 128) {
        const size_t off = row * DM + h * 128 + tid;
        fv[tid] = ex2(h2f(LF[off])); kv[tid] = bf2f(K1[off]); qv[tid] = bf2f(Q1[off]); iv[tid] = bf2f(I1[off]);
    }
    __syncthreads();
    const int e4 = tid & 31, dg = tid >> 5;
    const float* s0 = P.state_hgrn() + (size_t)(b * 8 + h) * 16384; float* so = P.sts() + (size_t)(b * 8 + h) * 16384;
    const f32x4 i4 = *(const LAS f32x4*)(iv + 4 * e4);
    f32x4 o4 = (f32x4){0.f, 0.f, 0.f, 0.f};
#pragma unroll
    for (int dd = 0; dd < 8; ++dd) {
        const int dq = 8 * dg + dd;
        const f32x4 sv = *(const f32x4*)(s0 + (size_t)dq * 128 + 4 * e4);
        const f32x4 sn = sv * fv[dq] + i4 * kv[dq];
        *(f32x4*)(so + (size_t)dq * 128 + 4 * e4) = sn;
        o4 += sn * qv[dq];
    }
    *(LAS f32x4*)(OP + dg * 128 + 4 * e4) = o4;
    __syncthreads();
    float o = 0.f;
    if (tid < 128) {
#pragma unroll
        for (int g = 0; g < 16; ++g) o += OP[g * 128 + tid];
        const float s = wsum(o * o);
        if (lane == 0) RS[tid >> 6] = s;
    }
    __syncthreads();
    if (tid < 128) {
        const float rinv = rsqrtf((RS[0] + RS[1]) * (1.f / 128.f) + EPS);
        const size_t off = row * DM + h * 128 + tid;
        MIX[off] = f2bf(o * rinv * P.c_out_norm()[tid] * bf2f(SG1[off]));
    }
    __syncthreads();
}


template <int K>
__device__ __forceinline__ void thin_unit(LAS unsigned char* lds, const bf16_t* A  , const bf16_t* Bt, int rg, int cg, f32x4 (&out)[4]) {
    const int tid = threadIdx.x, lane = tid & 63, w = __builtin_amdgcn_readfirstlane(tid >> 6), li = lane & 15, gq = lane >> 4;
    constexpr int KW = K / 8, NKS = KW / 32;
    const bf16_t* ap = A + (size_t)(16 * rg + li) * K + w * KW + 8 * gq;
    const bf16_t* bp = Bt + (size_t)(64 * cg + li) * K + w * KW + 8 * gq;
    f32x4 acc[4];
#pragma unroll
    for (int nb = 0; nb < 4; ++nb) acc[nb] = (f32x4){0.f, 0.f, 0.f, 0.f};
#pragma unroll
    for (int ks = 0; ks < NKS; ++ks) {
        const bf16x8 af = *(const bf16x8*)(ap + 32 * ks);
#pragma unroll
        for (int nb = 0; nb < 4; ++nb) {
            const bf16x8 bf = *(const bf16x8*)(bp + (size_t)(16 * nb) * K + 32 * ks);
            acc[nb] = mfma16(bf, af, acc[nb]);
        }
    }
    LAS f32x4* PART = (LAS f32x4*)lds;
#pragma unroll
    for (int nb = 0; nb < 4; ++nb) PART[(w * 4 + nb) * 64 + lane] = acc[nb];
    __syncthreads();
    if (w == 0) {
#pragma unroll
        for (int nb = 0; nb < 4; ++nb) {
            f32x4 s = PART[nb * 64 + lane];
#pragma unroll
            for (int p = 1; p < 8; ++p) s += PART[(p * 4 + nb) * 64 + lane];
            out[nb] = s;
        }
    }
    __syncthreads();
}
__device__ __forceinline__ void thin_epi_res(const f32x4 (&o)[4], int rg, int cg, const float* src_rows  , float* X, bf16_t* XB, float* SS) {
    const int lane = threadIdx.x & 63, li = lane & 15, gq = lane >> 4;
    const int row = MP + 16 * rg + li;
    float ss = 0.f;
#pragma unroll
    for (int h = 0; h < 2; ++h) {
        const int c0 = 64 * cg + 32 * h + 8 * gq;
        const float* sp = src_rows + (size_t)(16 * rg + li) * DM + c0;
        const f32x4 o0 = *(const f32x4*)sp + o[2 * h], o1 = *(const f32x4*)(sp + 4) + o[2 * h + 1];
        *(f32x4*)(X + (size_t)row * DM + c0) = o0; *(f32x4*)(X + (size_t)row * DM + c0 + 4) = o1;
        if (XB) { *(u32x4*)(XB + (size_t)row * DM + c0) = pack8(o0, o1); ss += sumsq4(o0) + sumsq4(o1); }
    }
    if (SS) { ss += __shfl_xor(ss, 16); ss += __shfl_xor(ss, 32); if (gq == 0) SS[(size_t)row * 16 + cg] = ss; }
}
__device__ __forceinline__ void thin_epi_inc(const f32x4 (&o)[4], int rg, int cg, const float* SS, const float* LBT, bf16_t* Q1, bf16_t* K1, bf16_t* I1, bf16_t* SG1, unsigned short* LF) {
    const int lane = threadIdx.x & 63, li = lane & 15, gq = lane >> 4;
    const int row = MP + 16 * rg + li;
    const float rinv = row_rinv(SS, row);
#pragma unroll
    for (int h = 0; h < 2; ++h) {
        const int col = 64 * cg + 32 * h + 8 * gq, type = col >> 10, c0 = col & 1023;
        const f32x4 v0 = o[2 * h] * rinv, v1 = o[2 * h + 1] * rinv;
        const size_t off = (size_t)row * DM + c0;
        if (type == 0) *(u32x4*)(Q1 + off) = pack8(v0, v1);
        else if (type == 2) *(u32x4*)(I1 + off) = pack8(v0, v1);
        else if (type == 3) {
            f32x4 s0, s1;
#pragma unroll
            for (int e = 0; e < 4; ++e) { s0[e] = sigm(v0[e]); s1[e] = sigm(v1[e]); }
            *(u32x4*)(SG1 + off) = pack8(s0, s1);
        } else {
            const f32x4 l0 = *(const f32x4*)(LBT + c0), l1 = *(const f32x4*)(LBT + c0 + 4);
            f32x4 k0, k1; float lf[8];
#pragma unroll
            for (int e = 0; e < 4; ++e) {
                const float f0 = l0[e] + (1.f - l0[e]) * sigm(v0[e]), f1 = l1[e] + (1.f - l1[e]) * sigm(v1[e]);
                k0[e] = 1.f - f0; k1[e] = 1.f - f1; lf[e] = __builtin_amdgcn_logf(f0); lf[4 + e] = __builtin_amdgcn_logf(f1);
            }
            u32x4 lw;
            lw.x = (unsigned)f2h(lf[0]) | ((unsigned)f2h(lf[1]) << 16); lw.y = (unsigned)f2h(lf[2]) | ((unsigned)f2h(lf[3]) << 16);
            lw.z = (unsigned)f2h(lf[4]) | ((unsigned)f2h(lf[5]) << 16); lw.w = (unsigned)f2h(lf[6]) | ((unsigned)f2h(lf[7]) << 16);
            *(u32x4*)(K1 + off) = pack8(k0, k1);
            *(u32x4*)(LF + off) = lw;
        }
    }
}

constexpr int NPH = 12;
__global__ void __launch_bounds__(512, 2) fwd_kernel(Args args) {
    extern __shared__ __attribute__((aligned(16))) unsigned char lds_raw[];
    LAS unsigned char* lds = (LAS unsigned char*)lds_raw;
    const int tid = threadIdx.x, blk = blockIdx.x, G = gridDim.x;
    const int wv = __builtin_amdgcn_readfirstlane(tid >> 6);
    const Args& P = args;
    unsigned char* ws = args.ws_;
    volatile LAS unsigned* MISC = (volatile LAS unsigned*)(lds + MISC_OFF);
    for (int u = tid; u < (LDS_BYTES - RING_BYTES) / 4; u += 512) ((LAS unsigned*)(lds + RING_BYTES))[u] = 0u;
    __syncthreads();
    const int lo = args.ph_lo, hi = args.ph_hi;
    const bool multi = (hi - lo) > 1;
    XcdBarrier bar; bar.bar = (unsigned*)(ws + WS_CTL) + CW_BAR; bar.x = 0; bar.st = nullptr;
    if (multi) bar = xcd_barrier_post((unsigned*)(ws + WS_CTL) + CW_BAR, MISC + 8);
#ifndef PHASE_MASK
#define PHASE_MASK 0xFFF
#endif
#define IN(k) ((((PHASE_MASK) >> (k)) & 1) && lo <= (k) && (k) < hi)
#define SEAM(k) do { if (IN(k) && IN((k) + 1) && rep_ == ((((REPEAT_MASK) >> (k)) & 1) ? 1 : 0)) xcd_barrier(bar); } while (0)
#ifndef REPEAT_MASK
#define REPEAT_MASK 0
#endif
#define REP(k) for (int rep_ = 0; rep_ < ((((REPEAT_MASK) >> (k)) & 1) ? 2 : 1); ++rep_)
    float* SS = (float*)(ws + WS_SS);
    bf16_t* RA = (bf16_t*)(ws + WS_A); bf16_t* RB = (bf16_t*)(ws + WS_B);

    if (IN(0)) REP(0) { p0_prologue(P, lds); SEAM(0);
#ifdef XBAR_EXTRA
        for (int i_ = 0; i_ < XBAR_EXTRA; ++i_) xcd_barrier(bar);
#endif
    }
    if (IN(1)) REP(1) {
        Gemm g{RA, (const bf16_t*)(ws + WS_W_INAB), MPAD, N_INAB, DM}; StaticOrder S; S.init(MPAD, N_INAB, G, blk);
        EpiInAb E{SS, (bf16_t*)(ws + WS_B + B_Q0), (bf16_t*)(ws + WS_B + B_K0), (bf16_t*)(ws + WS_B + B_V0), (bf16_t*)(ws + WS_B + B_U0), (bf16_t*)(ws + WS_B + B_GV0),
                  (float*)(ws + WS_LNS), P.q_norm(), P.k_norm(), P.nkp(), P.nvp(), P.nks(), P.nvs()};
        gemm_phase<EpiInAb, true>(lds, g, S, E);
        SEAM(1);
    }
    if (IN(2)) REP(2) {
#ifndef P2_MASK
#define P2_MASK 15
#endif
#ifndef P2_DUP
#define P2_DUP 0
#endif
        if (P2_DUP & 1) { const int b = blk >> 6, qb = (blk >> 1) & 31, kvh = blk & 1; attn_prompt_unit(P, lds, b, qb, kvh); }
        if (P2_DUP & 2) { const int b = blk >> 6, chunk = (blk >> 1) & 31, gh = blk & 1; gmlp_unit(P, lds, b, chunk, gh); }
        if (P2_MASK & 1) { const int b = blk >> 6, qb = (blk >> 1) & 31, kvh = blk & 1; attn_prompt_unit(P, lds, b, qb, kvh); }
        if (P2_MASK & 2) { const int b = blk >> 6, chunk = (blk >> 1) & 31, gh = blk & 1; gmlp_unit(P, lds, b, chunk, gh); }
        if (P2_MASK & 4) attn_sample_block(P, lds, blk >> 1, blk & 1);
        if ((P2_MASK & 8) && wv == 1 && blk < 128) gmlp_sample_wave(P, blk);
        __syncthreads();
        SEAM(2);
    }
    if (IN(3)) REP(3) {
        if (blk < 128) { f32x4 to[4]; thin_unit<DM>(lds, RA + (size_t)MP * DM, (const bf16_t*)(ws + WS_W_OUTAB), blk >> 4, blk & 15, to);
            if (wv == 0) thin_epi_res(to, blk >> 4, blk & 15, P.x_sample(), P.X(), RB + B_XB / 2, SS); }
        Gemm g{RA, (const bf16_t*)(ws + WS_W_OUTAB), MP, DM, DM}; StaticOrder S; S.init(MP, DM, G, blk);
        EpiRes E{P.x_prompt(), P.x_sample(), P.X(), RB + B_XB / 2, SS};
#ifdef P3_DUP
        gemm_phase<EpiRes, true>(lds, g, S, E);
#endif
        gemm_phase<EpiRes, true>(lds, g, S, E);
        SEAM(3);
    }
    if (IN(4)) REP(4) {
        Gemm g{RB + B_XB / 2, (const bf16_t*)(ws + WS_W_GU0), MPAD, N_GU, DM}; StaticOrder S; S.init(MPAD, N_GU, G, blk);
        EpiGU E{SS, RB + B_HID / 2};
        gemm_phase<EpiGU, true>(lds, g, S, E);
        SEAM(4);
    }
    if (IN(5)) REP(5) {
#ifdef THIN_DUP
        if (blk < 128) { f32x4 to[4]; thin_unit<FF>(lds, RB + B_HID / 2 + (size_t)MP * FF, (const bf16_t*)(ws + WS_W_DN0), blk >> 4, blk & 15, to); asm volatile("" :: "v"(to[0]), "v"(to[1]), "v"(to[2]), "v"(to[3])); }
#endif
        if (blk < 128) { f32x4 to[4]; thin_unit<FF>(lds, RB + B_HID / 2 + (size_t)MP * FF, (const bf16_t*)(ws + WS_W_DN0), blk >> 4, blk & 15, to);
            if (wv == 0) thin_epi_res(to, blk >> 4, blk & 15, P.X() + (size_t)MP * DM, P.X(), RA, SS); }
        Gemm g{RB + B_HID / 2, (const bf16_t*)(ws + WS_W_DN0), MP, DM, FF}; StaticOrder S; S.init(MP, DM, G, blk);
#ifdef P5_DUP
        { EpiRes Ed{P.X(), P.X(), P.sts(), RA, SS}; gemm_phase<EpiRes, true>(lds, g, S, Ed); }
#endif
        EpiRes E{nullptr, nullptr, P.X(), RA, SS};
        gemm_phase<EpiRes, true>(lds, g, S, E);
        SEAM(5);
    }
    if (IN(6)) REP(6) {
        for (int tu = blk; tu < 512; tu += G) { f32x4 to[4]; thin_unit<DM>(lds, RA + (size_t)MP * DM, (const bf16_t*)(ws + WS_W_INC), tu >> 6, tu & 63, to);
            if (wv == 0) thin_epi_inc(to, tu >> 6, tu & 63, SS, (const float*)(ws + WS_LBT), RB, RB + A_BYTES / 2, RB + 2 * (A_BYTES / 2), RB + 3 * (A_BYTES / 2), (unsigned short*)(RB + 4 * (A_BYTES / 2))); }
        Gemm g{RA, (const bf16_t*)(ws + WS_W_INC), MP, N_INC, DM}; StaticOrder S; S.init(MP, N_INC, G, blk);
        EpiInC E{SS, (const float*)(ws + WS_LBT), RB, RB + A_BYTES / 2, RB + 2 * (A_BYTES / 2), RB + 3 * (A_BYTES / 2), (unsigned short*)(RB + 4 * (A_BYTES / 2))};
#ifdef P6_DUP
        gemm_phase<EpiInC, true>(lds, g, S, E);
#endif
        gemm_phase<EpiInC, true>(lds, g, S, E);
        SEAM(6);
    }
    if (IN(7)) REP(7) {
#ifndef HG_DBG
#define HG_DBG 0
#endif
        if (!(HG_DBG & 2) && blk < 32 * NSEG) { const int bh = blk / NSEG, seg = blk % NSEG; if (seg < NSEG - 1) hgrn_run<false>(P, lds, bh >> 3, bh & 7, seg); }
        if (!(HG_DBG & 4)) for (int i = 0; i < 4; ++i) { const int su = blk * 4 + i; hgrn_sample_unit(P, lds, su >> 3, su & 7); }
        SEAM(7);
    }
    if (IN(8)) REP(8) {
#ifdef HG_PROBE
        if (blk < 32 * NSEG) { const int bh = blk / NSEG, seg = blk % NSEG; hgrn_run<true, HG_PROBE>(P, lds, bh >> 3, bh & 7, seg); }
#endif
        if (!(HG_DBG & 1)) { if (blk < 32 * NSEG) { const int bh = blk / NSEG, seg = blk % NSEG; hgrn_run<true>(P, lds, bh >> 3, bh & 7, seg); } }
        else { bf16_t* MIXz = (bf16_t*)(ws + WS_A); for (size_t i = (size_t)blk * 512 + tid; i < (size_t)MP * DM / 8; i += (size_t)G * 512) *(u32x4*)(MIXz + i * 8) = (u32x4){0u, 0u, 0u, 0u}; }
        SEAM(8);
    }
    if (IN(9)) REP(9) {
        if (blk < 128) { f32x4 to[4]; thin_unit<DM>(lds, RA + (size_t)MP * DM, (const bf16_t*)(ws + WS_W_OUTC), blk >> 4, blk & 15, to);
            if (wv == 0) thin_epi_res(to, blk >> 4, blk & 15, P.X() + (size_t)MP * DM, P.X(), RB + B_XB / 2, SS); }
        Gemm g{RA, (const bf16_t*)(ws + WS_W_OUTC), MP, DM, DM}; StaticOrder S; S.init(MP, DM, G, blk);
        EpiRes E{nullptr, nullptr, P.X(), RB + B_XB / 2, SS};
        gemm_phase<EpiRes, true>(lds, g, S, E);
        SEAM(9);
    }
    if (IN(10)) REP(10) {
        Gemm g{RB + B_XB / 2, (const bf16_t*)(ws + WS_W_GU1), MPAD, N_GU, DM}; StaticOrder S; S.init(MPAD, N_GU, G, blk);
        EpiGU E{SS, RB + B_HID / 2};
        gemm_phase<EpiGU, true>(lds, g, S, E);
        SEAM(10);
    }
    if (IN(11)) REP(11) {
        if (blk < 128) { f32x4 to[4]; thin_unit<FF>(lds, RB + B_HID / 2 + (size_t)MP * FF, (const bf16_t*)(ws + WS_W_DN1), blk >> 4, blk & 15, to);
            if (wv == 0) thin_epi_res(to, blk >> 4, blk & 15, P.X() + (size_t)MP * DM, P.X(), nullptr, nullptr); }
        Gemm g{RB + B_HID / 2, (const bf16_t*)(ws + WS_W_DN1), MP, DM, FF}; StaticOrder S; S.init(MP, DM, G, blk);
        EpiRes E{nullptr, nullptr, P.X(), nullptr, nullptr};
        gemm_phase<EpiRes, true>(lds, g, S, E);
    }
#undef IN
#undef SEAM
}
}

#ifndef NAIVE_FROM
#define NAIVE_FROM 4
#endif
#ifndef N_LAUNCH_SPLIT
#define N_LAUNCH_SPLIT 0
#endif

#if NAIVE_FROM < 4
static void naive_tail(void* const* d_in, float* out, float* ws, hipStream_t stream, int from) {
    using namespace nv;
    const float* state_hgrn = (const float*)d_in[4];
    const float* norm_mix = (const float*)d_in[5];
    const float* norm_ffn = (const float*)d_in[6];
    const float* w_in_c = (const float*)d_in[17];
    const float* c_lower_bounds = (const float*)d_in[18];
    const float* c_out_norm = (const float*)d_in[19];
    const float* w_out_c = (const float*)d_in[20];
    const float* w_gate = (const float*)d_in[21];
    const float* w_up = (const float*)d_in[22];
    const float* w_down = (const float*)d_in[23];
    float* y_prompt = out;
    float* y_sample = y_prompt + (size_t)NB * SEQ * D;
    float* st_prompt = y_sample + (size_t)DEC * D + 2 * 4 * 128 * 128 + 2 * (size_t)128 * 128 * 128 + 4 * 128 * 512 + 128 * 512;
    float* st_sample = st_prompt + (size_t)4 * 8 * 128 * 128;
    float* H = ws;
    float* Z = H + (size_t)4096 * 1024;
    float* V = Z + (size_t)4096 * 4096;
    float* MIX = V + (size_t)4096 * 512;
    float* G = MIX + (size_t)4096 * 1024;
    float* U = G + (size_t)4096 * 2816;
    (void)hipFuncSetAttribute((const void*)k_hgrn_scan, hipFuncAttributeMaxDynamicSharedMemorySize, (128 * 128 + 256) * 4);
    for (int grp = 0; grp < 5; ++grp) {
        const bool smp = (grp == 4);
        const int R = smp ? DEC : SEQ;
        float* x = smp ? y_sample : y_prompt + (size_t)grp * SEQ * D;
        const int rw = (R + 3) / 4;
        for (int l = 0; l < 2; ++l) {
            const int stage_mix = 2 * l, stage_ffn = 2 * l + 1;
            if (stage_mix >= from && l == 1) {
                k_rmsnorm<<<rw, 256, 0, stream>>>(x, norm_mix + l * D, H, R);
                k_gemm<0><<<dim3(C_IN / 64, R / 64), 256, 0, stream>>>(H, D, w_in_c, C_IN, Z, C_IN, D);
                float* O = H;
                if (!smp) {
                    k_hgrn_scan<<<8, 128, (128 * 128 + 256) * 4, stream>>>(Z, c_lower_bounds, nullptr, O, st_prompt + (size_t)grp * 8 * 128 * 128, R);
                } else {
                    for (int b = 0; b < DEC; ++b)
                        k_hgrn_scan<<<8, 128, (128 * 128 + 256) * 4, stream>>>(Z + (size_t)b * C_IN, c_lower_bounds, state_hgrn + (size_t)b * 8 * 128 * 128, O + (size_t)b * D, st_sample + (size_t)b * 8 * 128 * 128, 1);
                }
                k_hgrn_post<<<(R * 8 + 3) / 4, 256, 0, stream>>>(O, Z, c_out_norm, MIX, R);
                k_gemm<1><<<dim3(D / 64, R / 64), 256, 0, stream>>>(MIX, D, w_out_c, D, x, D, D);
            }
            if (stage_ffn >= from) {
                k_rmsnorm<<<rw, 256, 0, stream>>>(x, norm_ffn + l * D, H, R);
                k_gemm<0><<<dim3(FF / 64, R / 64), 256, 0, stream>>>(H, D, w_gate + (size_t)l * D * FF, FF, G, FF, D);
                k_gemm<0><<<dim3(FF / 64, R / 64), 256, 0, stream>>>(H, D, w_up + (size_t)l * D * FF, FF, U, FF, D);
                k_swiglu<<<(int)(((size_t)R * FF + 255) / 256), 256, 0, stream>>>(G, U, G, (size_t)R * FF);
                k_gemm<1><<<dim3(D / 64, R / 64), 256, 0, stream>>>(G, FF, w_down + (size_t)l * FF * D, D, x, D, FF);
            }
        }
    }
}

#endif

extern "C" void kernel_launch(void* const* d_in, const int* in_sizes, int n_in, void* d_out, int out_size, void* d_ws, size_t ws_size, hipStream_t stream) {
    using namespace fk;
    static int ready = 0;
    if (ready == 0) {
        ready = -1;
        if (n_in != 24 || ws_size < WS_END) { fprintf(stderr, "kernel_launch: unexpected n_in %d / ws_size %zu (need %zu)\n", n_in, ws_size, (size_t)WS_END); return; }
        if (hipFuncSetAttribute((const void*)fwd_kernel, hipFuncAttributeMaxDynamicSharedMemorySize, LDS_BYTES) != hipSuccess) { fprintf(stderr, "kernel_launch: hipFuncSetAttribute failed\n"); return; }
        int dev = 0, cus = 0, per_cu = 0;
        (void)hipGetDevice(&dev); (void)hipDeviceGetAttribute(&cus, hipDeviceAttributeMultiprocessorCount, dev);
        (void)hipOccupancyMaxActiveBlocksPerMultiprocessor(&per_cu, (const void*)fwd_kernel, 512, LDS_BYTES);
        if (cus != 256 || per_cu < 1) { fprintf(stderr, "kernel_launch: needs 256 CUs with >= 1 resident block each (cus %d, per_cu %d)\n", cus, per_cu); (void)hipGetLastError(); return; }
        ready = 1;
    }
    if (ready < 0) return;
    (void)hipMemsetAsync((char*)d_ws + WS_CTL, 0, CTL_BYTES, stream);
    Args a{};
    for (int i = 0; i < 24; ++i) a.in[i] = (const float*)d_in[i];
    a.out = (float*)d_out; a.ws_ = (unsigned char*)d_ws;
    const int last = (NAIVE_FROM >= 4) ? NPH : (NAIVE_FROM == 3 ? 10 : (NAIVE_FROM == 2 ? 6 : 4));
#if N_LAUNCH_SPLIT
    for (int p = 0; p < last; ++p) { a.ph_lo = p; a.ph_hi = p + 1; hipLaunchKernelGGL(fwd_kernel, dim3(256), dim3(512), LDS_BYTES, stream, a); }
#else
#ifdef PREFIX_PROBE
    a.ph_lo = 0; a.ph_hi = PREFIX_PROBE;
    hipLaunchKernelGGL(fwd_kernel, dim3(256), dim3(512), LDS_BYTES, stream, a);
    (void)hipMemsetAsync((char*)d_ws + WS_CTL, 0, CTL_BYTES, stream);
#endif
    a.ph_lo = 0; a.ph_hi = last;
    hipLaunchKernelGGL(fwd_kernel, dim3(256), dim3(512), LDS_BYTES, stream, a);
#endif
#if NAIVE_FROM < 4
    naive_tail(d_in, (float*)d_out, (float*)d_ws, stream, NAIVE_FROM);
#endif
}
```

Baseline: 1.237 ms.

## Keep residual in bf16, cache RMS row scales in LDS, split HGRN scan

Several changes land together. The residual stream between phases is now kept only in bf16 instead of being read and written as fp32, with fp32 output written only in the final phase. Per-row RMS inverse scales are prefetched into an LDS table during the GEMM instead of being recomputed in each epilogue. The HGRN chunk scan is split into a separate state-only pass and an output pass, with the forget gate stored directly rather than as its log. Weight conversion is reordered to iterate over N-tiles first, and debug duplicate paths are removed. The goal is less fp32 memory traffic and fewer transcendental ops, at the cost of bf16 rounding in the residual stream.

```diff
diff --git a/kernel.hip b/kernel.hip
--- a/kernel.hip
+++ b/kernel.hip
@@ -187,6 +187,8 @@
 #define PG8_SCHED __builtin_amdgcn_sched_barrier(0)
     Unit cur, nxt; int ui = 0;
     if (!S.next(0, cur)) return;
+    LAS float* rtab = (LAS float*)(lds + RING_BYTES + 1024);
+    if constexpr (Epi::USE_RINV) { if (tid < 256) rtab[tid] = E.rinv_row(cur.pm * BM + tid); }
     f32x4 acc[2][2][4][2];
 #pragma unroll
     for (int a = 0; a < 2; ++a)
@@ -221,7 +223,10 @@
             PG8_WAIT_V(8); PG8_WAIT_L(0); PG8_BAR; PG8_MMA(1, 0, At, B0); PG8_MMA(1, 1, At, B1); PG8_BAR; PG8_SCHED;
         }
         if constexpr (ALIGN_EPI) { if (wr == 0) PG8_BAR; }
-        E(acc, cur, wr, wc, fr, fq);
+        float rnext = 0.f;
+        if constexpr (Epi::USE_RINV) { if (has_next && tid < 256) rnext = E.rinv_row(nxt.pm * BM + tid); }
+        E(acc, cur, wr, wc, fr, fq, rtab + (ui & 1) * 256);
+        if constexpr (Epi::USE_RINV) { if (has_next && tid < 256) rtab[((ui + 1) & 1) * 256 + tid] = rnext; }
         if (!has_next) break;
 #pragma unroll
         for (int a = 0; a < 2; ++a)
@@ -295,9 +300,9 @@
     if (map == 1) return 256 * pn + 128 * bj + 32 * wc + 8 * fq + 4 * n + e;
     which = n; return 128 * pn + 32 * wc + 8 * fq + 4 * bj + e;
 }
-__device__ __forceinline__ void wconv_item(LAS unsigned char* lds, const float* w_s0, const float* w_s1, const int w_srcN, const float* w_gs, bf16_t* w_dst, const int w_K, const int w_map, int item) {
+__device__ __forceinline__ void wconv_item(LAS unsigned char* lds, const float* w_s0, const float* w_s1, const int w_srcN, const float* w_gs, bf16_t* w_dst, const int w_K, const int w_map, const int w_nnt, int item) {
     const int tid = threadIdx.x, lane = tid & 63, wv = tid >> 6;
-    const int nkt = w_K / 64, nt = item / nkt, kt = item % nkt, n0 = nt * 64, k0 = kt * 64;
+    const int nt = item % w_nnt, kt = item / w_nnt, n0 = nt * 64, k0 = kt * 64;
     LAS bf16_t* T = (LAS bf16_t*)lds;
     int which; const int col = slot_col(w_map, n0 + lane, which);
     const float* src = which ? w_s1 : w_s0;
@@ -320,9 +325,13 @@
 __device__ __forceinline__ void p0_prologue(const Args& P, LAS unsigned char* lds) {
     const int tid = threadIdx.x, lane = tid & 63, wv = tid >> 6, blk = blockIdx.x, G = gridDim.x;
     unsigned char* ws = P.ws();
+#ifndef P0_DUP
+#define P0_DUP 0
+#endif
+    for (int dupw_ = 0; dupw_ < ((P0_DUP & 1) ? 2 : 1); ++dupw_) {
     int base = 0;
 #define WCONV(S0, S1, SRCN, GS, DST, KK, NSL, MAP) do { const int nit_ = ((NSL) / 64) * ((KK) / 64); \
-        for (int i_ = (blk - base % G + G) % G; i_ < nit_; i_ += G) wconv_item(lds, S0, S1, SRCN, GS, (bf16_t*)(ws + (DST)), KK, MAP, i_); base += nit_; } while (0)
+        for (int i_ = (blk - base % G + G) % G; i_ < nit_; i_ += G) wconv_item(lds, S0, S1, SRCN, GS, (bf16_t*)(ws + (DST)), KK, MAP, (NSL) / 64, i_); base += nit_; } while (0)
     WCONV(P.w_in_ab(), nullptr, N_INAB, P.norm_mix(), WS_W_INAB, DM, N_INAB, 0);
     WCONV(P.w_out_ab(), nullptr, DM, nullptr, WS_W_OUTAB, DM, DM, 1);
     WCONV(P.w_gate(), P.w_up(), FF, P.norm_ffn(), WS_W_GU0, DM, N_GU, 2);
@@ -332,8 +341,10 @@
     WCONV(P.w_gate() + (size_t)DM * FF, P.w_up() + (size_t)DM * FF, FF, P.norm_ffn() + DM, WS_W_GU1, DM, N_GU, 2);
     WCONV(P.w_down() + (size_t)FF * DM, nullptr, DM, nullptr, WS_W_DN1, FF, DM, 1);
 #undef WCONV
+    }
     bf16_t* XB = (bf16_t*)(ws + WS_A);
     float* SS = (float*)(ws + WS_SS);
+    for (int dupx_ = 0; dupx_ < ((P0_DUP & 2) ? 2 : 1); ++dupx_)
     for (int row = blk * 8 + wv; row < MTOT; row += G * 8) {
         const float* xr = (row < MP) ? P.x_prompt() + (size_t)row * DM : P.x_sample() + (size_t)(row - MP) * DM;
         float s = 0.f;
@@ -368,8 +379,10 @@
 __device__ __forceinline__ float sumsq4(f32x4 v) { return (v[0] * v[0] + v[1] * v[1]) + (v[2] * v[2] + v[3] * v[3]); }
 
 struct EpiInAb {
+    static constexpr bool USE_RINV = true;
+    __device__ __forceinline__ float rinv_row(int row) const { return row_rinv(SS, row); }
     const float* SS; bf16_t *Q, *K, *V, *U, *GV; float* LNS; const float *qn, *kn; float *nkp, *nvp, *nks, *nvs;
-    __device__ __forceinline__ void operator()(const f32x4 (&acc)[2][2][4][2], const Unit& u, int wr, int wc, int fr, int fq) const {
+    __device__ __forceinline__ void operator()(const f32x4 (&acc)[2][2][4][2], const Unit& u, int wr, int wc, int fr, int fq, const LAS float* rt) const {
         const int pn = u.pn;
 #pragma unroll
         for (int ai = 0; ai < 2; ++ai)
@@ -377,7 +390,7 @@
             for (int m = 0; m < 4; ++m) {
                 const int row = u.pm * BM + ai * HALF + wr * 64 + m * 16 + fr;
                 if (row >= MTOT) continue;
-                const float rinv = row_rinv(SS, row);
+                const float rinv = rt[ai * HALF + wr * 64 + m * 16 + fr];
                 f32x4 v[2][2];
 #pragma unroll
                 for (int bj = 0; bj < 2; ++bj)
@@ -436,43 +449,66 @@
     }
 };
 
-struct EpiRes {
-    const float* xin_p; const float* xin_s;
-    float* X; bf16_t* XB; float* SS;
-    __device__ __forceinline__ void operator()(const f32x4 (&acc)[2][2][4][2], const Unit& u, int wr, int wc, int fr, int fq) const {
-#pragma unroll
-        for (int ai = 0; ai < 2; ++ai)
+template <int MODE> struct EpiRes {
+    static constexpr bool USE_RINV = false;
+    __device__ __forceinline__ float rinv_row(int) const { return 0.f; }
+    const float* xin_p; const float* xin_s; const bf16_t* RB_;
+    bf16_t* OB; float* OF; float* SS;
+    __device__ __forceinline__ void operator()(const f32x4 (&acc)[2][2][4][2], const Unit& u, int wr, int wc, int fr, int fq, const LAS float* rt) const {
+#pragma unroll
+        for (int ai = 0; ai < 2; ++ai) {
+            f32x4 pre[4][2][2];
+#pragma unroll
+            for (int m = 0; m < 4; ++m) {
+                const int row = u.pm * BM + ai * HALF + wr * 64 + m * 16 + fr;
+                const int rr = row < MTOT ? row : 0;
+#pragma unroll
+                for (int bj = 0; bj < 2; ++bj) {
+                    const int c0 = u.pn * BM + bj * HALF + wc * 32 + 8 * fq;
+                    if (MODE == 0) {
+                        const float* src = (rr < MP) ? xin_p + (size_t)rr * DM : xin_s + (size_t)(rr - MP) * DM;
+                        pre[m][bj][0] = *(const f32x4*)(src + c0); pre[m][bj][1] = *(const f32x4*)(src + c0 + 4);
+                    } else {
+                        const u32x4 w = *(const u32x4*)(RB_ + (size_t)rr * DM + c0);
+                        pre[m][bj][0] = (f32x4){bflo(w.x), bfhi(w.x), bflo(w.y), bfhi(w.y)}; pre[m][bj][1] = (f32x4){bflo(w.z), bfhi(w.z), bflo(w.w), bfhi(w.w)};
+                    }
+                }
+            }
+            asm volatile("" ::: "memory");
 #pragma unroll
             for (int m = 0; m < 4; ++m) {
                 const int row = u.pm * BM + ai * HALF + wr * 64 + m * 16 + fr;
                 if (row >= MTOT) continue;
-                const float* src = xin_p ? ((row < MP) ? xin_p + (size_t)row * DM : xin_s + (size_t)(row - MP) * DM) : X + (size_t)row * DM;
                 float ss = 0.f;
 #pragma unroll
                 for (int bj = 0; bj < 2; ++bj) {
                     const int c0 = u.pn * BM + bj * HALF + wc * 32 + 8 * fq;
-                    const f32x4 o0 = *(const f32x4*)(src + c0) + acc[ai][bj][m][0], o1 = *(const f32x4*)(src + c0 + 4) + acc[ai][bj][m][1];
-                    *(f32x4*)(X + (size_t)row * DM + c0) = o0; *(f32x4*)(X + (size_t)row * DM + c0 + 4) = o1;
-                    if (XB) { *(u32x4*)(XB + (size_t)row * DM + c0) = pack8(o0, o1); ss += sumsq4(o0) + sumsq4(o1); }
+                    const f32x4 o0 = pre[m][bj][0] + acc[ai][bj][m][0], o1 = pre[m][bj][1] + acc[ai][bj][m][1];
+                    if (MODE == 2) { *(f32x4*)(OF + (size_t)row * DM + c0) = o0; *(f32x4*)(OF + (size_t)row * DM + c0 + 4) = o1; }
+                    else { *(u32x4*)(OB + (size_t)row * DM + c0) = pack8(o0, o1); ss += sumsq4(o0) + sumsq4(o1); }
                 }
-                if (SS) {
+                if (MODE != 2) {
                     ss += __shfl_xor(ss, 16); ss += __shfl_xor(ss, 32);
                     if (fq == 0) SS[(size_t)row * 16 + u.pn * 4 + wc] = ss;
                 }
             }
+            asm volatile("" ::: "memory");
+        }
     }
 };
 
 struct EpiGU {
+    static constexpr bool USE_RINV = true;
+    __device__ __forceinline__ float rinv_row(int row) const { return row_rinv(SS, row); }
     const float* SS; bf16_t* HID;
-    __device__ __forceinline__ void operator()(const f32x4 (&acc)[2][2][4][2], const Unit& u, int wr, int wc, int fr, int fq) const {
+    __device__ __forceinline__ void operator()(const f32x4 (&acc)[2][2][4][2], const Unit& u, int wr, int wc, int fr, int fq, const LAS float* rt) const {
 #pragma unroll
         for (int ai = 0; ai < 2; ++ai)
 #pragma unroll
             for (int m = 0; m < 4; ++m) {
                 const int row = u.pm * BM + ai * HALF + wr * 64 + m * 16 + fr;
                 if (row >= MTOT) continue;
-                const float rinv = row_rinv(SS, row);
+                const float rinv = rt[ai * HALF + wr * 64 + m * 16 + fr];
                 f32x4 h[2];
 #pragma unroll
                 for (int bj = 0; bj < 2; ++bj) {
@@ -486,8 +522,10 @@
 };
 
 struct EpiInC {
+    static constexpr bool USE_RINV = true;
+    __device__ __forceinline__ float rinv_row(int row) const { return row_rinv(SS, row); }
     const float* SS; const float* LBT; bf16_t *Q1, *K1, *I1, *SG1; unsigned short* LF;
-    __device__ __forceinline__ void operator()(const f32x4 (&acc)[2][2][4][2], const Unit& u, int wr, int wc, int fr, int fq) const {
+    __device__ __forceinline__ void operator()(const f32x4 (&acc)[2][2][4][2], const Unit& u, int wr, int wc, int fr, int fq, const LAS float* rt) const {
         const int type = u.pn >> 2, cb = (u.pn & 3) * 256;
 #pragma unroll
         for (int ai = 0; ai < 2; ++ai)
@@ -495,7 +533,7 @@
             for (int m = 0; m < 4; ++m) {
                 const int row = u.pm * BM + ai * HALF + wr * 64 + m * 16 + fr;
                 if (row >= MTOT) continue;
-                const float rinv = row_rinv(SS, row);
+                const float rinv = rt[ai * HALF + wr * 64 + m * 16 + fr];
 #pragma unroll
                 for (int bj = 0; bj < 2; ++bj) {
                     const int c0 = cb + bj * HALF + wc * 32 + 8 * fq;
@@ -515,7 +553,7 @@
 #pragma unroll
                         for (int e = 0; e < 4; ++e) {
                             const float f0 = l0[e] + (1.f - l0[e]) * sigm(v0[e]), f1 = l1[e] + (1.f - l1[e]) * sigm(v1[e]);
-                            k0[e] = 1.f - f0; k1[e] = 1.f - f1; lf[e] = __builtin_amdgcn_logf(f0); lf[4 + e] = __builtin_amdgcn_logf(f1);
+                            k0[e] = 1.f - f0; k1[e] = 1.f - f1; lf[e] = f0; lf[4 + e] = f1;
                         }
                         lw.x = (unsigned)f2h(lf[0]) | ((unsigned)f2h(lf[1]) << 16); lw.y = (unsigned)f2h(lf[2]) | ((unsigned)f2h(lf[3]) << 16);
                         lw.z = (unsigned)f2h(lf[4]) | ((unsigned)f2h(lf[5]) << 16); lw.w = (unsigned)f2h(lf[6]) | ((unsigned)f2h(lf[7]) << 16);
@@ -823,117 +861,174 @@
     *(u32x4*)(MIX + row * DM + 512 + c) = pack8(o0, o1);
 }
 
-template <bool WITH_O, int MODE = 0>
-__device__ __forceinline__ void hgrn_run(const Args& P, LAS unsigned char* lds, int b, int h, int seg) {
+__device__ __forceinline__ void hgrn_scan_a(const Args& P, LAS unsigned char* lds, int b, int h, int seg) {
+    const int tid = threadIdx.x, lane = tid & 63, w = __builtin_amdgcn_readfirstlane(tid >> 6), li = lane & 15, gq = lane >> 4;
+    unsigned char* ws = P.ws();
+    const bf16_t* K1 = (const bf16_t*)(ws + WS_B + A_BYTES); const bf16_t* I1 = (const bf16_t*)(ws + WS_B + 2 * A_BYTES); const unsigned short* F1 = (const unsigned short*)(ws + WS_B + 4 * A_BYTES);
+    float* SLOC = (float*)(ws + WS_SLOC); float* ATOT = (float*)(ws + WS_ATOT);
+    LAS bf16_t* KHT = (LAS bf16_t*)lds; LAS bf16_t* VT = (LAS bf16_t*)(lds + 34816); LAS float* TOT = (LAS float*)(lds + 69632);
+    const int dp = lane, rg = w;
+    const int unit = (b * 8 + h) * NSEG + seg;
+    const size_t rowseg = (size_t)b * SEQ + (size_t)seg * SEGLEN;
+    const size_t col2 = (size_t)h * 128 + 2 * dp;
+    f32x4 Sacc[8];
+#pragma unroll
+    for (int db = 0; db < 8; ++db) Sacc[db] = (f32x4){0.f, 0.f, 0.f, 0.f};
+    float C0 = 1.f, C1 = 1.f;
+    constexpr int NSB = SEGLEN / 128;
+    unsigned fr[16], kr[16], ir[16];
+#pragma unroll
+    for (int j = 0; j < 16; ++j) { const size_t off = (rowseg + (size_t)(NSB - 1) * 128 + 16 * rg + j) * DM + col2; fr[j] = *(const unsigned*)(F1 + off); kr[j] = *(const unsigned*)(K1 + off); ir[j] = *(const unsigned*)(I1 + off); }
+    for (int sb = NSB - 1; sb >= 0; --sb) {
+        float e0[16], e1[16]; unsigned kk[16], vv[16];
+        { float p0 = 1.f, p1 = 1.f;
+#pragma unroll
+          for (int j = 15; j >= 0; --j) { e0[j] = p0; e1[j] = p1; p0 *= h2f((unsigned short)(fr[j] & 0xffffu)); p1 *= h2f((unsigned short)(fr[j] >> 16)); kk[j] = kr[j]; vv[j] = ir[j]; }
+          *(LAS f32x2*)(TOT + rg * 128 + 2 * dp) = (f32x2){p0, p1}; }
+        { const int nsb = sb > 0 ? sb - 1 : sb;
+#pragma unroll
+          for (int j = 0; j < 16; ++j) { const size_t off = (rowseg + (size_t)nsb * 128 + 16 * rg + j) * DM + col2; fr[j] = *(const unsigned*)(F1 + off); kr[j] = *(const unsigned*)(K1 + off); ir[j] = *(const unsigned*)(I1 + off); } }
+        __syncthreads();
+        float g0 = C0, g1 = C1, t0 = 1.f, t1 = 1.f;
+#pragma unroll
+        for (int r2 = 0; r2 < 8; ++r2) { const f32x2 tt = *(const LAS f32x2*)(TOT + r2 * 128 + 2 * dp); t0 *= tt.x; t1 *= tt.y; if (r2 > rg) { g0 *= tt.x; g1 *= tt.y; } }
+        {
+            unsigned k0w[8], k1w[8], v0w[8], v1w[8];
+#pragma unroll
+            for (int jj = 0; jj < 8; ++jj) {
+                const int ja = 2 * jj, jb = 2 * jj + 1;
+                k0w[jj] = cvt_pk_bf16(bflo(kk[ja]) * (e0[ja] * g0), bflo(kk[jb]) * (e0[jb] * g0));
+                k1w[jj] = cvt_pk_bf16(bfhi(kk[ja]) * (e1[ja] * g1), bfhi(kk[jb]) * (e1[jb] * g1));
+                v0w[jj] = (vv[ja] & 0xffffu) | (vv[jb] << 16);
+                v1w[jj] = (vv[ja] >> 16) | (vv[jb] & 0xffff0000u);
+            }
+            LAS u32x4* kp0 = (LAS u32x4*)(KHT + (2 * dp) * 136 + 16 * rg); LAS u32x4* kp1 = (LAS u32x4*)(KHT + (2 * dp + 1) * 136 + 16 * rg);
+            LAS u32x4* vp0 = (LAS u32x4*)(VT + (2 * dp) * 136 + 16 * rg); LAS u32x4* vp1 = (LAS u32x4*)(VT + (2 * dp + 1) * 136 + 16 * rg);
+            kp0[0] = (u32x4){k0w[0], k0w[1], k0w[2], k0w[3]}; kp0[1] = (u32x4){k0w[4], k0w[5], k0w[6], k0w[7]};
+            kp1[0] = (u32x4){k1w[0], k1w[1], k1w[2], k1w[3]}; kp1[1] = (u32x4){k1w[4], k1w[5], k1w[6], k1w[7]};
+            vp0[0] = (u32x4){v0w[0], v0w[1], v0w[2], v0w[3]}; vp0[1] = (u32x4){v0w[4], v0w[5], v0w[6], v0w[7]};
+            vp1[0] = (u32x4){v1w[0], v1w[1], v1w[2], v1w[3]}; vp1[1] = (u32x4){v1w[4], v1w[5], v1w[6], v1w[7]};
+        }
+        C0 *= t0; C1 *= t1;
+        __syncthreads();
+#pragma unroll
+        for (int ks = 0; ks < 4; ++ks) {
+            const bf16x8 bb = *(const LAS bf16x8*)(VT + (16 * w + li) * 136 + 32 * ks + 8 * gq);
+#pragma unroll
+            for (int db = 0; db < 8; ++db) {
+                const bf16x8 a = *(const LAS bf16x8*)(KHT + (16 * db + li) * 136 + 32 * ks + 8 * gq);
+                Sacc[db] = mfma16(a, bb, Sacc[db]);
+            }
+        }
+        __syncthreads();
+    }
+    float* sl = SLOC + (size_t)unit * 16384;
+#pragma unroll
+    for (int db = 0; db < 8; ++db)
+#pragma unroll
+        for (int r = 0; r < 4; ++r) sl[((w * 8 + db) * 4 + r) * 64 + lane] = Sacc[db][r];
+    if (rg == 0) *(f32x2*)(ATOT + (size_t)unit * 128 + 2 * dp) = (f32x2){C0, C1};
+}
+
+template <int MODE = 0>
+__device__ __forceinline__ void hgrn_scan_b(const Args& P, LAS unsigned char* lds, int b, int h, int seg) {
     const int tid = threadIdx.x, lane = tid & 63, w = __builtin_amdgcn_readfirstlane(tid >> 6), li = lane & 15, gq = lane >> 4;
     unsigned char* ws = P.ws();
     const bf16_t* Q1 = (const bf16_t*)(ws + WS_B); const bf16_t* K1 = (const bf16_t*)(ws + WS_B + A_BYTES); const bf16_t* I1 = (const bf16_t*)(ws + WS_B + 2 * A_BYTES);
-    const bf16_t* SG1 = (const bf16_t*)(ws + WS_B + 3 * A_BYTES); const unsigned short* LF = (const unsigned short*)(ws + WS_B + 4 * A_BYTES);
+    const bf16_t* SG1 = (const bf16_t*)(ws + WS_B + 3 * A_BYTES); const unsigned short* F1 = (const unsigned short*)(ws + WS_B + 4 * A_BYTES);
     bf16_t* MIX = (bf16_t*)(ws + WS_A);
-    float* SLOC = (float*)(ws + WS_SLOC); float* ATOT = (float*)(ws + WS_ATOT);
+    const float* SLOC = (const float*)(ws + WS_SLOC); const float* ATOT = (const float*)(ws + WS_ATOT);
     LAS bf16_t* QT = (LAS bf16_t*)lds; LAS bf16_t* KT = (LAS bf16_t*)(lds + 8704); LAS bf16_t* KHT = (LAS bf16_t*)(lds + 17408); LAS bf16_t* VT = (LAS bf16_t*)(lds + 27648);
     LAS bf16_t* ATT = (LAS bf16_t*)(lds + 37888); LAS bf16_t* ST = (LAS bf16_t*)(lds + 40448);
-    LAS float* AC = (LAS float*)(lds + 75264); LAS float* TOT = (LAS float*)(lds + 75776); LAS float* PS = (LAS float*)(lds + 77824);
-    const int d = tid & 127, rg = tid >> 7;
-    const int unit = (b * 8 + h) * NSEG + seg;
+    LAS float* AC = (LAS float*)(lds + 75264); LAS float* TOT = (LAS float*)(lds + 75776); LAS float* OT = (LAS float*)(lds + 79872);
+    const int dp = lane, rg = w;
     f32x4 Sacc[8];
 #pragma unroll
     for (int db = 0; db < 8; ++db) Sacc[db] = (f32x4){0.f, 0.f, 0.f, 0.f};
-    if (WITH_O) {
-        for (int i = 0; i < (MODE == 4 ? 0 : seg); ++i) {
-            const int ui = (b * 8 + h) * NSEG + i;
-            const float* sl = SLOC + (size_t)ui * 16384; const float* at = ATOT + (size_t)ui * 128;
-#pragma unroll
-            for (int db = 0; db < 8; ++db) {
-                const f32x4 a4 = *(const f32x4*)(at + 16 * db + 4 * gq);
-#pragma unroll
-                for (int r = 0; r < 4; ++r) Sacc[db][r] = Sacc[db][r] * a4[r] + sl[((w * 8 + db) * 4 + r) * 64 + lane];
-            }
-        }
-#pragma unroll
-        for (int db = 0; db < 8; ++db) *(LAS u32x2*)(ST + (16 * w + li) * 136 + 16 * db + 4 * gq) = pack4(Sacc[db]);
-    }
+    for (int i = 0; i < (MODE == 1 ? 0 : seg); ++i) {
+        const int ui = (b * 8 + h) * NSEG + i;
+        const float* sl = SLOC + (size_t)ui * 16384; const float* at = ATOT + (size_t)ui * 128;
+#pragma unroll
+        for (int db = 0; db < 8; ++db) {
+            const f32x4 a4 = *(const f32x4*)(at + 16 * db + 4 * gq);
+#pragma unroll
+            for (int r = 0; r < 4; ++r) Sacc[db][r] = Sacc[db][r] * a4[r] + sl[((w * 8 + db) * 4 + r) * 64 + lane];
+        }
+    }
+#pragma unroll
+    for (int db = 0; db < 8; ++db) *(LAS u32x2*)(ST + (16 * w + li) * 136 + 16 * db + 4 * gq) = pack4(Sacc[db]);
     const size_t rowseg = (size_t)b * SEQ + (size_t)seg * SEGLEN;
-    const size_t colq = (size_t)h * 128 + d;
-    constexpr int NCH = SEGLEN / CH;
-    unsigned short lfr[8], kr[8], qr[8], ir[8], sgr[8];
-#pragma unroll
-    for (int j = 0; j < 8; ++j) {
-        const size_t off = (rowseg + 8 * rg + j) * DM + colq;
-        lfr[j] = LF[off]; kr[j] = K1[off]; ir[j] = I1[off]; if (WITH_O) qr[j] = Q1[off];
-    }
-    const size_t ocol = (size_t)h * 128 + 16 * w + li;
-    if (WITH_O) {
-#pragma unroll
-        for (int q = 0; q < 8; ++q) sgr[q] = SG1[(rowseg + 16 * (q >> 2) + 4 * gq + (q & 3)) * DM + ocol];
-    }
-    const float wn = WITH_O ? P.c_out_norm()[16 * w + li] : 0.f;
-    float gsum = 0.f;
-    unsigned short outp[8];
+    const size_t col2 = (size_t)h * 128 + 2 * dp;
+    constexpr int NCH = (MODE == 2) ? 1 : SEGLEN / CH;
+    const int ot = tid >> 4, oe = (tid & 15) * 8;
+    const f32x4 wn0 = *(const f32x4*)(P.c_out_norm() + oe), wn1 = *(const f32x4*)(P.c_out_norm() + oe + 4);
+    unsigned fr[4], kr[4], qr[4], ir[4]; u32x4 sgr;
+#pragma unroll
+    for (int j = 0; j < 4; ++j) { const size_t off = (rowseg + 4 * rg + j) * DM + col2; fr[j] = *(const unsigned*)(F1 + off); kr[j] = *(const unsigned*)(K1 + off); ir[j] = *(const unsigned*)(I1 + off); qr[j] = *(const unsigned*)(Q1 + off); }
+    sgr = *(const u32x4*)(SG1 + (rowseg + ot) * DM + h * 128 + oe);
     for (int c = 0; c < NCH; ++c) {
         const size_t row0 = rowseg + (size_t)c * CH;
-        float cum[8], kf[8], qf[8], sgf[8]; unsigned short iv[8];
-        { float s = 0.f;
-#pragma unroll
-          for (int j = 0; j < 8; ++j) { s += h2f(lfr[j]); cum[j] = s; kf[j] = bf2f(kr[j]); iv[j] = ir[j]; if (WITH_O) { qf[j] = bf2f(qr[j]); sgf[j] = bf2f(sgr[j]); } } }
+        float a0[4], a1[4]; unsigned kk[4], qq[4], vv[4];
+        { float p0 = 1.f, p1 = 1.f;
+#pragma unroll
+          for (int j = 0; j < 4; ++j) { p0 *= h2f((unsigned short)(fr[j] & 0xffffu)); p1 *= h2f((unsigned short)(fr[j] >> 16)); a0[j] = p0; a1[j] = p1; kk[j] = kr[j]; qq[j] = qr[j]; vv[j] = ir[j]; }
+          *(LAS f32x2*)(TOT + rg * 128 + 2 * dp) = (f32x2){p0, p1}; }
+        const u32x4 sgc = sgr;
         { const size_t nrow = row0 + ((c + 1 < NCH) ? CH : 0);
 #pragma unroll
-          for (int j = 0; j < 8; ++j) {
-              const size_t off2 = (nrow + 8 * rg + j) * DM + colq;
-              if (MODE != 3) { lfr[j] = LF[off2]; kr[j] = K1[off2]; ir[j] = I1[off2]; if (WITH_O) qr[j] = Q1[off2]; }
-          }
-          if (WITH_O) {
-#pragma unroll
-              for (int q = 0; q < 8; ++q) if (MODE != 3) sgr[q] = SG1[(nrow + 16 * (q >> 2) + 4 * gq + (q & 3)) * DM + ocol];
-              if (c > 0 && MODE != 5) {
-#pragma unroll
-                  for (int q = 0; q < 8; ++q) MIX[(row0 - CH + 16 * (q >> 2) + 4 * gq + (q & 3)) * DM + ocol] = outp[q];
-              }
-          }
-        }
-        TOT[rg * 128 + d] = cum[7];
+          for (int j = 0; j < 4; ++j) { const size_t off = (nrow + 4 * rg + j) * DM + col2; fr[j] = *(const unsigned*)(F1 + off); kr[j] = *(const unsigned*)(K1 + off); ir[j] = *(const unsigned*)(I1 + off); qr[j] = *(const unsigned*)(Q1 + off); }
+          sgr = *(const u32x4*)(SG1 + (nrow + ot) * DM + h * 128 + oe); }
         __syncthreads();
-        const float t0 = TOT[d], t1 = TOT[128 + d], t2 = TOT[256 + d], t3 = TOT[384 + d];
-        const float off = (rg > 0 ? t0 : 0.f) + (rg > 1 ? t1 : 0.f) + (rg > 2 ? t2 : 0.f);
-        const float bc = (t0 + t1) + (t2 + t3);
-#pragma unroll
-        for (int j = 0; j < 8; ++j) {
-            const float B = off + cum[j];
-            const int t = 8 * rg + j;
-            if (WITH_O) { QT[t * 136 + d] = f2bf(qf[j] * ex2(B)); KT[t * 136 + d] = f2bf(kf[j] * ex2(-B)); }
-            KHT[d * 40 + t] = f2bf(kf[j] * ex2(bc - B));
-            VT[d * 40 + t] = iv[j];
-        }
-        if (rg == 0) { AC[d] = ex2(bc); gsum += bc; }
+        float g0 = 1.f, g1 = 1.f, t0 = 1.f, t1 = 1.f;
+#pragma unroll
+        for (int r2 = 0; r2 < 8; ++r2) { const f32x2 tt = *(const LAS f32x2*)(TOT + r2 * 128 + 2 * dp); t0 *= tt.x; t1 *= tt.y; if (r2 < rg) { g0 *= tt.x; g1 *= tt.y; } }
+        {
+            unsigned kh0[2], kh1[2], v0w[2], v1w[2];
+            float kh0f[4], kh1f[4];
+#pragma unroll
+            for (int j = 0; j < 4; ++j) {
+                const float A0 = a0[j] * g0, A1 = a1[j] * g1, r0 = __builtin_amdgcn_rcpf(A0), r1 = __builtin_amdgcn_rcpf(A1);
+                const float kt0 = bflo(kk[j]) * r0, kt1 = bfhi(kk[j]) * r1;
+                const int t = 4 * rg + j;
+                *(LAS unsigned*)(QT + t * 136 + 2 * dp) = cvt_pk_bf16(bflo(qq[j]) * A0, bfhi(qq[j]) * A1);
+                *(LAS unsigned*)(KT + t * 136 + 2 * dp) = cvt_pk_bf16(kt0, kt1);
+                kh0f[j] = kt0 * t0; kh1f[j] = kt1 * t1;
+            }
+            kh0[0] = cvt_pk_bf16(kh0f[0], kh0f[1]); kh0[1] = cvt_pk_bf16(kh0f[2], kh0f[3]);
+            kh1[0] = cvt_pk_bf16(kh1f[0], kh1f[1]); kh1[1] = cvt_pk_bf16(kh1f[2], kh1f[3]);
+            v0w[0] = (vv[0] & 0xffffu) | (vv[1] << 16); v0w[1] = (vv[2] & 0xffffu) | (vv[3] << 16);
+            v1w[0] = (vv[0] >> 16) | (vv[1] & 0xffff0000u); v1w[1] = (vv[2] >> 16) | (vv[3] & 0xffff0000u);
+            *(LAS u32x2*)(KHT + (2 * dp) * 40 + 4 * rg) = (u32x2){kh0[0], kh0[1]}; *(LAS u32x2*)(KHT + (2 * dp + 1) * 40 + 4 * rg) = (u32x2){kh1[0], kh1[1]};
+            *(LAS u32x2*)(VT + (2 * dp) * 40 + 4 * rg) = (u32x2){v0w[0], v0w[1]}; *(LAS u32x2*)(VT + (2 * dp + 1) * 40 + 4 * rg) = (u32x2){v1w[0], v1w[1]};
+            if (rg == 0) *(LAS f32x2*)(AC + 2 * dp) = (f32x2){t0, t1};
+        }
         __syncthreads();
         f32x4 O[2];
-        if (WITH_O) {
-#pragma unroll
-            for (int tb = 0; tb < 2; ++tb) {
-                O[tb] = (f32x4){0.f, 0.f, 0.f, 0.f};
+#pragma unroll
+        for (int tb = 0; tb < 2; ++tb) {
+            O[tb] = (f32x4){0.f, 0.f, 0.f, 0.f};
+#pragma unroll
+            for (int ks = 0; ks < 4; ++ks) {
+                const bf16x8 a = *(const LAS bf16x8*)(QT + (16 * tb + li) * 136 + 32 * ks + 8 * gq);
+                const bf16x8 bb = *(const LAS bf16x8*)(ST + (16 * w + li) * 136 + 32 * ks + 8 * gq);
+                O[tb] = mfma16(a, bb, O[tb]);
+            }
+        }
+        if (w < 4) {
+            const int tb = w >> 1, sb = w & 1;
+            f32x4 at = (f32x4){0.f, 0.f, 0.f, 0.f};
+            if (!(tb == 0 && sb == 1)) {
 #pragma unroll
                 for (int ks = 0; ks < 4; ++ks) {
                     const bf16x8 a = *(const LAS bf16x8*)(QT + (16 * tb + li) * 136 + 32 * ks + 8 * gq);
-                    const bf16x8 bb = *(const LAS bf16x8*)(ST + (16 * w + li) * 136 + 32 * ks + 8 * gq);
-                    O[tb] = mfma16(a, bb, O[tb]);
+                    const bf16x8 bb = *(const LAS bf16x8*)(KT + (16 * sb + li) * 136 + 32 * ks + 8 * gq);
+                    at = mfma16(a, bb, at);
                 }
             }
-            if (w < 4) {
-                const int tb = w >> 1, sb = w & 1;
-                f32x4 at = (f32x4){0.f, 0.f, 0.f, 0.f};
-                if (!(tb == 0 && sb == 1)) {
-#pragma unroll
-                    for (int ks = 0; ks < 4; ++ks) {
-                        const bf16x8 a = *(const LAS bf16x8*)(QT + (16 * tb + li) * 136 + 32 * ks + 8 * gq);
-                        const bf16x8 bb = *(const LAS bf16x8*)(KT + (16 * sb + li) * 136 + 32 * ks + 8 * gq);
-                        at = mfma16(a, bb, at);
-                    }
-                }
-#pragma unroll
-                for (int r = 0; r < 4; ++r) {
-                    const int t = 16 * tb + 4 * gq + r, s = 16 * sb + li;
-                    ATT[t * 40 + s] = (s <= t) ? f2bf(at[r]) : (bf16_t)0;
-                }
+#pragma unroll
+            for (int r = 0; r < 4; ++r) {
+                const int t = 16 * tb + 4 * gq + r, s = 16 * sb + li;
+                ATT[t * 40 + s] = (s <= t) ? f2bf(at[r]) : (bf16_t)0;
             }
         }
 #pragma unroll
@@ -942,53 +1037,33 @@
             const bf16x8 bb = *(const LAS bf16x8*)(VT + (16 * w + li) * 40 + 8 * gq);
             const f32x4 a4 = *(const LAS f32x4*)(AC + 16 * db + 4 * gq);
             Sacc[db] = mfma16(a, bb, Sacc[db] * a4);
-            if (WITH_O) *(LAS u32x2*)(ST + (16 * w + li) * 136 + 16 * db + 4 * gq) = pack4(Sacc[db]);
-        }
-        if (WITH_O) {
-            __syncthreads();
-#pragma unroll
-            for (int tb = 0; tb < 2; ++tb) {
-                const bf16x8 a = *(const LAS bf16x8*)(ATT + (16 * tb + li) * 40 + 8 * gq);
-                const bf16x8 bb = *(const LAS bf16x8*)(VT + (16 * w + li) * 40 + 8 * gq);
-                O[tb] = mfma16(a, bb, O[tb]);
-#pragma unroll
-                for (int r = 0; r < 4; ++r) {
-                    float q2 = O[tb][r] * O[tb][r];
-                    q2 += __shfl_xor(q2, 1); q2 += __shfl_xor(q2, 2); q2 += __shfl_xor(q2, 4); q2 += __shfl_xor(q2, 8);
-                    PS[w * 32 + 16 * tb + 4 * gq + r] = q2;
-                }
-            }
-            __syncthreads();
-#pragma unroll
-            for (int q = 0; q < 8; ++q) {
-                const int t = 16 * (q >> 2) + 4 * gq + (q & 3);
-                float ss = 0.f;
-#pragma unroll
-                for (int ww = 0; ww < 8; ++ww) ss += PS[ww * 32 + t];
-                const float rinv = rsqrtf(ss * (1.f / 128.f) + EPS);
-                outp[q] = f2bf(O[q >> 2][q & 3] * rinv * wn * sgf[q]);
-            }
-        } else {
-            __syncthreads();
-        }
-    }
-    if (WITH_O) {
-#pragma unroll
-        for (int q = 0; q < 8; ++q) MIX[(rowseg + (size_t)(NCH - 1) * CH + 16 * (q >> 2) + 4 * gq + (q & 3)) * DM + ocol] = outp[q];
-        if (seg == NSEG - 1) {
-            float* so = P.stp() + (size_t)(b * 8 + h) * 16384;
-#pragma unroll
-            for (int db = 0; db < 8; ++db)
-#pragma unroll
-                for (int r = 0; r < 4; ++r) so[(size_t)(16 * db + 4 * gq + r) * 128 + 16 * w + li] = Sacc[db][r];
-        }
-    } else {
-        float* sl = SLOC + (size_t)unit * 16384;
+            *(LAS u32x2*)(ST + (16 * w + li) * 136 + 16 * db + 4 * gq) = pack4(Sacc[db]);
+        }
+        __syncthreads();
+#pragma unroll
+        for (int tb = 0; tb < 2; ++tb) {
+            const bf16x8 a = *(const LAS bf16x8*)(ATT + (16 * tb + li) * 40 + 8 * gq);
+            const bf16x8 bb = *(const LAS bf16x8*)(VT + (16 * w + li) * 40 + 8 * gq);
+            O[tb] = mfma16(a, bb, O[tb]);
+#pragma unroll
+            for (int r = 0; r < 4; ++r) OT[(16 * tb + 4 * gq + r) * 132 + 16 * w + li] = O[tb][r];
+        }
+        __syncthreads();
+        {
+            const f32x4 o0 = *(const LAS f32x4*)(OT + ot * 132 + oe), o1 = *(const LAS f32x4*)(OT + ot * 132 + oe + 4);
+            float ss = sumsq4(o0) + sumsq4(o1);
+            ss += __shfl_xor(ss, 1); ss += __shfl_xor(ss, 2); ss += __shfl_xor(ss, 4); ss += __shfl_xor(ss, 8);
+            const float rinv = rsqrtf(ss * (1.f / 128.f) + EPS);
+            const f32x4 s0 = (f32x4){bflo(sgc.x), bfhi(sgc.x), bflo(sgc.y), bfhi(sgc.y)}, s1 = (f32x4){bflo(sgc.z), bfhi(sgc.z), bflo(sgc.w), bfhi(sgc.w)};
+            *(u32x4*)(MIX + (row0 + ot) * DM + h * 128 + oe) = pack8(o0 * wn0 * s0 * rinv, o1 * wn1 * s1 * rinv);
+        }
+    }
+    if (seg == NSEG - 1) {
+        float* so = P.stp() + (size_t)(b * 8 + h) * 16384;
 #pragma unroll
         for (int db = 0; db < 8; ++db)
 #pragma unroll
-            for (int r = 0; r < 4; ++r) sl[((w * 8 + db) * 4 + r) * 64 + lane] = Sacc[db][r];
-        if (rg == 0) ATOT[(size_t)unit * 128 + d] = ex2(gsum);
+            for (int r = 0; r < 4; ++r) so[(size_t)(16 * db + 4 * gq + r) * 128 + 16 * w + li] = Sacc[db][r];
     }
     __syncthreads();
 }
@@ -1003,7 +1078,7 @@
     const size_t row = (size_t)MP + b;
     if (tid < 128) {
         const size_t off = row * DM + h * 128 + tid;
-        fv[tid] = ex2(h2f(LF[off])); kv[tid] = bf2f(K1[off]); qv[tid] = bf2f(Q1[off]); iv[tid] = bf2f(I1[off]);
+        fv[tid] = h2f(LF[off]); kv[tid] = bf2f(K1[off]); qv[tid] = bf2f(Q1[off]); iv[tid] = bf2f(I1[off]);
     }
     __syncthreads();
     const int e4 = tid & 31, dg = tid >> 5;
@@ -1070,19 +1145,22 @@
     }
     __syncthreads();
 }
-__device__ __forceinline__ void thin_epi_res(const f32x4 (&o)[4], int rg, int cg, const float* src_rows  , float* X, bf16_t* XB, float* SS) {
+template <int MODE>
+__device__ __forceinline__ void thin_epi_res(const f32x4 (&o)[4], int rg, int cg, const float* xin_s, const bf16_t* RB_, bf16_t* OB, float* OF, float* SS) {
     const int lane = threadIdx.x & 63, li = lane & 15, gq = lane >> 4;
     const int row = MP + 16 * rg + li;
     float ss = 0.f;
 #pragma unroll
     for (int h = 0; h < 2; ++h) {
         const int c0 = 64 * cg + 32 * h + 8 * gq;
-        const float* sp = src_rows + (size_t)(16 * rg + li) * DM + c0;
-        const f32x4 o0 = *(const f32x4*)sp + o[2 * h], o1 = *(const f32x4*)(sp + 4) + o[2 * h + 1];
-        *(f32x4*)(X + (size_t)row * DM + c0) = o0; *(f32x4*)(X + (size_t)row * DM + c0 + 4) = o1;
-        if (XB) { *(u32x4*)(XB + (size_t)row * DM + c0) = pack8(o0, o1); ss += sumsq4(o0) + sumsq4(o1); }
-    }
-    if (SS) { ss += __shfl_xor(ss, 16); ss += __shfl_xor(ss, 32); if (gq == 0) SS[(size_t)row * 16 + cg] = ss; }
+        f32x4 p0, p1;
+        if (MODE == 0) { const float* sp = xin_s + (size_t)(16 * rg + li) * DM + c0; p0 = *(const f32x4*)sp; p1 = *(const f32x4*)(sp + 4); }
+        else { const u32x4 w = *(const u32x4*)(RB_ + (size_t)row * DM + c0); p0 = (f32x4){bflo(w.x), bfhi(w.x), bflo(w.y), bfhi(w.y)}; p1 = (f32x4){bflo(w.z), bfhi(w.z), bflo(w.w), bfhi(w.w)}; }
+        const f32x4 o0 = p0 + o[2 * h], o1 = p1 + o[2 * h + 1];
+        if (MODE == 2) { *(f32x4*)(OF + (size_t)row * DM + c0) = o0; *(f32x4*)(OF + (size_t)row * DM + c0 + 4) = o1; }
+        else { *(u32x4*)(OB + (size_t)row * DM + c0) = pack8(o0, o1); ss += sumsq4(o0) + sumsq4(o1); }
+    }
+    if (MODE != 2) { ss += __shfl_xor(ss, 16); ss += __shfl_xor(ss, 32); if (gq == 0) SS[(size_t)row * 16 + cg] = ss; }
 }
 __device__ __forceinline__ void thin_epi_inc(const f32x4 (&o)[4], int rg, int cg, const float* SS, const float* LBT, bf16_t* Q1, bf16_t* K1, bf16_t* I1, bf16_t* SG1, unsigned short* LF) {
     const int lane = threadIdx.x & 63, li = lane & 15, gq = lane >> 4;
@@ -1106,7 +1184,7 @@
 #pragma unroll
             for (int e = 0; e < 4; ++e) {
                 const float f0 = l0[e] + (1.f - l0[e]) * sigm(v0[e]), f1 = l1[e] + (1.f - l1[e]) * sigm(v1[e]);
-                k0[e] = 1.f - f0; k1[e] = 1.f - f1; lf[e] = __builtin_amdgcn_logf(f0); lf[4 + e] = __builtin_amdgcn_logf(f1);
+                k0[e] = 1.f - f0; k1[e] = 1.f - f1; lf[e] = f0; lf[4 + e] = f1;
             }
             u32x4 lw;
             lw.x = (unsigned)f2h(lf[0]) | ((unsigned)f2h(lf[1]) << 16); lw.y = (unsigned)f2h(lf[2]) | ((unsigned)f2h(lf[3]) << 16);
@@ -1174,13 +1252,10 @@
     }
     if (IN(3)) REP(3) {
         if (blk < 128) { f32x4 to[4]; thin_unit<DM>(lds, RA + (size_t)MP * DM, (const bf16_t*)(ws + WS_W_OUTAB), blk >> 4, blk & 15, to);
-            if (wv == 0) thin_epi_res(to, blk >> 4, blk & 15, P.x_sample(), P.X(), RB + B_XB / 2, SS); }
+            if (wv == 0) thin_epi_res<0>(to, blk >> 4, blk & 15, P.x_sample(), nullptr, RB + B_XB / 2, nullptr, SS); }
         Gemm g{RA, (const bf16_t*)(ws + WS_W_OUTAB), MP, DM, DM}; StaticOrder S; S.init(MP, DM, G, blk);
-        EpiRes E{P.x_prompt(), P.x_sample(), P.X(), RB + B_XB / 2, SS};
-#ifdef P3_DUP
-        gemm_phase<EpiRes, true>(lds, g, S, E);
-#endif
-        gemm_phase<EpiRes, true>(lds, g, S, E);
+        EpiRes<0> E{P.x_prompt(), P.x_sample(), nullptr, RB + B_XB / 2, nullptr, SS};
+        gemm_phase<EpiRes<0>, true>(lds, g, S, E);
         SEAM(3);
     }
     if (IN(4)) REP(4) {
@@ -1190,23 +1265,19 @@
         SEAM(4);
     }
     if (IN(5)) REP(5) {
-#ifdef THIN_DUP
-        if (blk < 128) { f32x4 to[4]; thin_unit<FF>(lds, RB + B_HID / 2 + (size_t)MP * FF, (const bf16_t*)(ws + WS_W_DN0), blk >> 4, blk & 15, to); asm volatile("" :: "v"(to[0]), "v"(to[1]), "v"(to[2]), "v"(to[3])); }
-#endif
+        bf16_t* RX = (bf16_t*)P.X();
         if (blk < 128) { f32x4 to[4]; thin_unit<FF>(lds, RB + B_HID / 2 + (size_t)MP * FF, (const bf16_t*)(ws + WS_W_DN0), blk >> 4, blk & 15, to);
-            if (wv == 0) thin_epi_res(to, blk >> 4, blk & 15, P.X() + (size_t)MP * DM, P.X(), RA, SS); }
+            if (wv == 0) thin_epi_res<1>(to, blk >> 4, blk & 15, nullptr, RB + B_XB / 2, RX, nullptr, SS); }
         Gemm g{RB + B_HID / 2, (const bf16_t*)(ws + WS_W_DN0), MP, DM, FF}; StaticOrder S; S.init(MP, DM, G, blk);
-#ifdef P5_DUP
-        { EpiRes Ed{P.X(), P.X(), P.sts(), RA, SS}; gemm_phase<EpiRes, true>(lds, g, S, Ed); }
-#endif
-        EpiRes E{nullptr, nullptr, P.X(), RA, SS};
-        gemm_phase<EpiRes, true>(lds, g, S, E);
+        EpiRes<1> E{nullptr, nullptr, RB + B_XB / 2, RX, nullptr, SS};
+        gemm_phase<EpiRes<1>, true>(lds, g, S, E);
         SEAM(5);
     }
     if (IN(6)) REP(6) {
-        for (int tu = blk; tu < 512; tu += G) { f32x4 to[4]; thin_unit<DM>(lds, RA + (size_t)MP * DM, (const bf16_t*)(ws + WS_W_INC), tu >> 6, tu & 63, to);
+        const bf16_t* RX = (const bf16_t*)P.X();
+        for (int tu = blk; tu < 512; tu += G) { f32x4 to[4]; thin_unit<DM>(lds, RX + (size_t)MP * DM, (const bf16_t*)(ws + WS_W_INC), tu >> 6, tu & 63, to);
             if (wv == 0) thin_epi_inc(to, tu >> 6, tu & 63, SS, (const float*)(ws + WS_LBT), RB, RB + A_BYTES / 2, RB + 2 * (A_BYTES / 2), RB + 3 * (A_BYTES / 2), (unsigned short*)(RB + 4 * (A_BYTES / 2))); }
-        Gemm g{RA, (const bf16_t*)(ws + WS_W_INC), MP, N_INC, DM}; StaticOrder S; S.init(MP, N_INC, G, blk);
+        Gemm g{RX, (const bf16_t*)(ws + WS_W_INC), MP, N_INC, DM}; StaticOrder S; S.init(MP, N_INC, G, blk);
         EpiInC E{SS, (const float*)(ws + WS_LBT), RB, RB + A_BYTES / 2, RB + 2 * (A_BYTES / 2), RB + 3 * (A_BYTES / 2), (unsigned short*)(RB + 4 * (A_BYTES / 2))};
 #ifdef P6_DUP
         gemm_phase<EpiInC, true>(lds, g, S, E);
@@ -1218,24 +1289,25 @@
 #ifndef HG_DBG
 #define HG_DBG 0
 #endif
-        if (!(HG_DBG & 2) && blk < 32 * NSEG) { const int bh = blk / NSEG, seg = blk % NSEG; if (seg < NSEG - 1) hgrn_run<false>(P, lds, bh >> 3, bh & 7, seg); }
+        if (!(HG_DBG & 2) && blk < 32 * NSEG) { const int bh = blk / NSEG, seg = blk % NSEG; if (seg < NSEG - 1) hgrn_scan_a(P, lds, bh >> 3, bh & 7, seg); }
         if (!(HG_DBG & 4)) for (int i = 0; i < 4; ++i) { const int su = blk * 4 + i; hgrn_sample_unit(P, lds, su >> 3, su & 7); }
         SEAM(7);
     }
     if (IN(8)) REP(8) {
 #ifdef HG_PROBE
-        if (blk < 32 * NSEG) { const int bh = blk / NSEG, seg = blk % NSEG; hgrn_run<true, HG_PROBE>(P, lds, bh >> 3, bh & 7, seg); }
-#endif
-        if (!(HG_DBG & 1)) { if (blk < 32 * NSEG) { const int bh = blk / NSEG, seg = blk % NSEG; hgrn_run<true>(P, lds, bh >> 3, bh & 7, seg); } }
+        if (blk < 32 * NSEG) { const int bh = blk / NSEG, seg = blk % NSEG; hgrn_scan_b<HG_PROBE>(P, lds, bh >> 3, bh & 7, seg); }
+#endif
+        if (!(HG_DBG & 1)) { if (blk < 32 * NSEG) { const int bh = blk / NSEG, seg = blk % NSEG; hgrn_scan_b<0>(P, lds, bh >> 3, bh & 7, seg); } }
         else { bf16_t* MIXz = (bf16_t*)(ws + WS_A); for (size_t i = (size_t)blk * 512 + tid; i < (size_t)MP * DM / 8; i += (size_t)G * 512) *(u32x4*)(MIXz + i * 8) = (u32x4){0u, 0u, 0u, 0u}; }
         SEAM(8);
     }
     if (IN(9)) REP(9) {
+        const bf16_t* RX = (const bf16_t*)P.X();
         if (blk < 128) { f32x4 to[4]; thin_unit<DM>(lds, RA + (size_t)MP * DM, (const bf16_t*)(ws + WS_W_OUTC), blk >> 4, blk & 15, to);
-            if (wv == 0) thin_epi_res(to, blk >> 4, blk & 15, P.X() + (size_t)MP * DM, P.X(), RB + B_XB / 2, SS); }
+            if (wv == 0) thin_epi_res<1>(to, blk >> 4, blk & 15, nullptr, RX, RB + B_XB / 2, nullptr, SS); }
         Gemm g{RA, (const bf16_t*)(ws + WS_W_OUTC), MP, DM, DM}; StaticOrder S; S.init(MP, DM, G, blk);
-        EpiRes E{nullptr, nullptr, P.X(), RB + B_XB / 2, SS};
-        gemm_phase<EpiRes, true>(lds, g, S, E);
+        EpiRes<1> E{nullptr, nullptr, RX, RB + B_XB / 2, nullptr, SS};
+        gemm_phase<EpiRes<1>, true>(lds, g, S, E);
         SEAM(9);
     }
     if (IN(10)) REP(10) {
@@ -1246,10 +1318,10 @@
     }
     if (IN(11)) REP(11) {
         if (blk < 128) { f32x4 to[4]; thin_unit<FF>(lds, RB + B_HID / 2 + (size_t)MP * FF, (const bf16_t*)(ws + WS_W_DN1), blk >> 4, blk & 15, to);
-            if (wv == 0) thin_epi_res(to, blk >> 4, blk & 15, P.X() + (size_t)MP * DM, P.X(), nullptr, nullptr); }
+            if (wv == 0) thin_epi_res<2>(to, blk >> 4, blk & 15, nullptr, RB + B_XB / 2, nullptr, P.X(), nullptr); }
         Gemm g{RB + B_HID / 2, (const bf16_t*)(ws + WS_W_DN1), MP, DM, FF}; StaticOrder S; S.init(MP, DM, G, blk);
-        EpiRes E{nullptr, nullptr, P.X(), nullptr, nullptr};
-        gemm_phase<EpiRes, true>(lds, g, S, E);
+        EpiRes<2> E{nullptr, nullptr, RB + B_XB / 2, nullptr, P.X(), nullptr};
+        gemm_phase<EpiRes<2>, true>(lds, g, S, E);
     }
 #undef IN
 #undef SEAM
```

Result: faster. 1.101 ms (-11.0%).
